# Performance work log

Hardware: AMD Instinct MI355X
Metric: run time of the kernel (lower is better)

Reference implementation:

```python
"""Hybrid bidirectional encoder trunk (Hymba-style parallel head groups), 4 layers.

Each layer:  x += W_out [ gnorm(PoolMixer) | gnorm(MLA) | gnorm(Hyena) ] ( of W_in rmsnorm(x) )
             x += W_down( silu(dwconv3(gate)) * value ),  [gate|value] = W_up rmsnorm(x)
The same parameter arrays are applied to two request batches:
  x_prompt (BATCH, SEQ, D_MODEL)        -> y_prompt (BATCH, SEQ, D_MODEL)
  x_sample (DEC_BATCH, DEC_SEQ, D_MODEL) -> y_sample (DEC_BATCH, DEC_SEQ, D_MODEL)
All token mixers are bidirectional (no causal masks, centred windows, two-sided filters).
"""
import math
import jax, jax.numpy as jnp
from jax import lax

D_MODEL = 2048
BATCH = 8
SEQ = 2048
DEPTH = 4
DEC_BATCH = 16
DEC_SEQ = 2048

D_MIX = D_MODEL
POOL_DIM = D_MIX // 4
POOL_WINDOWS = (2, 4, 8, 16)
POOL_GROUP = POOL_DIM // len(POOL_WINDOWS)
MLA_HEADS = 8
QK_NOPE = 128
QK_ROPE = 64
QK_HEAD = QK_NOPE + QK_ROPE
V_HEAD = 128
MLA_DIM = MLA_HEADS * V_HEAD
Q_LORA = D_MODEL // 4
KV_LORA = D_MODEL // 8
ROPE_THETA = 10000.0
Q_BLOCK = 128
HY_DIM = D_MIX - POOL_DIM - MLA_DIM
HY_ORDER = 2
N_BANDS = 8
N_POS_FEAT = 1 + 2 * N_BANDS
FILT_HIDDEN = 64
HY_FAST_DECAY = 0.3
HY_SLOW_DECAY = 1.5
HY_DECAY_TARGET = 1e-2
D_FF = 5632
NORM_EPS = 1e-6
D_IN = POOL_DIM + Q_LORA + KV_LORA + QK_ROPE + (HY_ORDER + 1) * HY_DIM


def _rms_norm(x, g):
    xf = x.astype(jnp.float32)
    y = xf * lax.rsqrt(jnp.mean(xf * xf, axis=-1, keepdims=True) + NORM_EPS)
    return (y * g.astype(jnp.float32)).astype(x.dtype)


def _dwconv3(x, w, b):
    xp = jnp.pad(x, ((0, 0), (1, 1), (0, 0)))
    return xp[:, :-2] * w[0] + xp[:, 1:-1] * w[1] + xp[:, 2:] * w[2] + b


def _pool_mixer(u, pool_w, pool_scale):
    B, L, _ = u.shape
    uf = u.astype(jnp.float32)
    csum = jnp.concatenate([jnp.zeros((B, 1, POOL_DIM), jnp.float32), jnp.cumsum(uf, axis=1)], axis=1)
    pos = jnp.arange(L)
    outs = []
    for g, w in enumerate(POOL_WINDOWS):
        half = w // 2
        lo = jnp.maximum(pos - half, 0)
        hi = jnp.minimum(pos + half, L)
        sl = slice(g * POOL_GROUP, (g + 1) * POOL_GROUP)
        cg = csum[..., sl]
        mean = (cg[:, hi] - cg[:, lo]) / (hi - lo).astype(jnp.float32)[:, None]
        pooled = (mean - uf[..., sl]).astype(u.dtype)
        outs.append(pooled @ pool_w[g])
    return jnp.concatenate(outs, axis=-1) * pool_scale


def _rope(x, L):
    freqs = ROPE_THETA ** (-jnp.arange(0, QK_ROPE, 2, dtype=jnp.float32) / QK_ROPE)
    ang = jnp.arange(L, dtype=jnp.float32)[:, None] * freqs[None, :]
    cos = jnp.cos(ang)[None, :, None, :]
    sin = jnp.sin(ang)[None, :, None, :]
    xf = x.astype(jnp.float32)
    x1, x2 = xf[..., :QK_ROPE // 2], xf[..., QK_ROPE // 2:]
    return jnp.concatenate([x1 * cos - x2 * sin, x1 * sin + x2 * cos], axis=-1).astype(x.dtype)


def _mla(c_q, c_kv, k_pe, q_norm_g, w_uq, kv_norm_g, w_ukv, qh_g, kh_g):
    B, L, _ = c_q.shape
    q = (_rms_norm(c_q, q_norm_g) @ w_uq).reshape(B, L, MLA_HEADS, QK_HEAD)
    kv = (_rms_norm(c_kv, kv_norm_g) @ w_ukv).reshape(B, L, MLA_HEADS, QK_NOPE + V_HEAD)
    k_nope, v = kv[..., :QK_NOPE], kv[..., QK_NOPE:]
    k = jnp.concatenate([k_nope, jnp.broadcast_to(k_pe[:, :, None, :], (B, L, MLA_HEADS, QK_ROPE))], axis=-1)
    q = _rms_norm(q, qh_g)
    k = _rms_norm(k, kh_g)
    q = jnp.concatenate([q[..., :QK_NOPE], _rope(q[..., QK_NOPE:], L)], axis=-1)
    k = jnp.concatenate([k[..., :QK_NOPE], _rope(k[..., QK_NOPE:], L)], axis=-1)
    scale = QK_HEAD ** -0.5
    nblk = L // Q_BLOCK
    qb = q.reshape(B, nblk, Q_BLOCK, MLA_HEADS, QK_HEAD).transpose(1, 0, 2, 3, 4)

    def attend(q_blk):
        s = jnp.einsum('bqhd,bkhd->bhqk', q_blk, k, preferred_element_type=jnp.float32) * scale
        p = jax.nn.softmax(s, axis=-1).astype(v.dtype)
        return jnp.einsum('bhqk,bkhd->bqhd', p, v)

    o = lax.map(attend, qb)
    return o.transpose(1, 0, 2, 3, 4).reshape(B, L, MLA_DIM)


def _hyena_filter(L, w1, b1, freq, w2, b2, w3, b3):
    f32 = jnp.float32
    t = jnp.linspace(0.0, 1.0, L, dtype=f32)[:, None]
    w = 2.0 * math.pi * jnp.arange(L, dtype=f32)[:, None] / L
    bands = jnp.linspace(1e-4, N_BANDS - 1, N_BANDS, dtype=f32)[None, :]
    z = jnp.concatenate([t, jnp.cos(bands * w), -jnp.sin(bands * w)], axis=-1)
    fr = freq.astype(f32)
    h = jnp.sin(fr * (z @ w1.astype(f32) + b1.astype(f32)))
    h = jnp.sin(fr * (h @ w2.astype(f32) + b2.astype(f32)))
    h = (h @ w3.astype(f32) + b3.astype(f32)).reshape(L, 2, HY_DIM)
    max_decay = math.log(HY_DECAY_TARGET) / HY_FAST_DECAY
    min_decay = math.log(HY_DECAY_TARGET) / HY_SLOW_DECAY
    deltas = jnp.linspace(min_decay, max_decay, HY_DIM, dtype=f32)
    h = h * jnp.exp(-t * jnp.abs(deltas))[:, None, :]
    return jnp.concatenate([h[:, 0], jnp.zeros((1, HY_DIM), f32), h[:0:-1, 1]], axis=0)


def _hyena(u, conv_w, conv_b, bias, w1, b1, freq, w2, b2, w3, b3):
    B, L, _ = u.shape
    u = _dwconv3(u, conv_w, conv_b)
    x0, x1, v = u[..., :HY_DIM], u[..., HY_DIM:2 * HY_DIM], u[..., 2 * HY_DIM:]
    z = (v * x1).astype(jnp.float32)
    kern = _hyena_filter(L, w1, b1, freq, w2, b2, w3, b3)
    K = jnp.fft.rfft(kern, n=2 * L, axis=0)
    Z = jnp.fft.rfft(z, n=2 * L, axis=1)
    y = jnp.fft.irfft(Z * K[None], n=2 * L, axis=1)[:, :L] + z * bias.astype(jnp.float32)
    return (y * x0.astype(jnp.float32)).astype(u.dtype)


def _layer(x, attn_norm_g, w_in, pool_w, pool_scale, mla_q_norm_g, mla_w_uq, mla_kv_norm_g, mla_w_ukv,
           mla_q_head_norm_g, mla_k_head_norm_g, hy_conv_w, hy_conv_b, hy_filt_w1, hy_filt_b1, hy_filt_freq,
           hy_filt_w2, hy_filt_b2, hy_filt_w3, hy_filt_b3, hy_bias, grp_norm_g, w_out, ffn_norm_g, ffn_w_up,
           ffn_conv_w, ffn_conv_b, ffn_w_down):
    h = _rms_norm(x, attn_norm_g)
    proj = h @ w_in
    o0 = POOL_DIM
    o1 = o0 + Q_LORA
    o2 = o1 + KV_LORA
    o3 = o2 + QK_ROPE
    y_a = _pool_mixer(proj[..., :o0], pool_w, pool_scale)
    y_b = _mla(proj[..., o0:o1], proj[..., o1:o2], proj[..., o2:o3], mla_q_norm_g, mla_w_uq,
               mla_kv_norm_g, mla_w_ukv, mla_q_head_norm_g, mla_k_head_norm_g)
    y_c = _hyena(proj[..., o3:], hy_conv_w, hy_conv_b, hy_bias, hy_filt_w1, hy_filt_b1, hy_filt_freq,
                 hy_filt_w2, hy_filt_b2, hy_filt_w3, hy_filt_b3)
    mixed = jnp.concatenate([
        _rms_norm(y_a, grp_norm_g[:POOL_DIM]),
        _rms_norm(y_b, grp_norm_g[POOL_DIM:POOL_DIM + MLA_DIM]),
        _rms_norm(y_c, grp_norm_g[POOL_DIM + MLA_DIM:]),
    ], axis=-1)
    x = x + (mixed @ w_out).astype(x.dtype)
    h = _rms_norm(x, ffn_norm_g)
    up = h @ ffn_w_up
    gate = _dwconv3(up[..., :D_FF], ffn_conv_w, ffn_conv_b)
    act = jax.nn.silu(gate) * up[..., D_FF:]
    return x + (act @ ffn_w_down).astype(x.dtype)


def setup_inputs(seed: int = 0) -> dict:
    key = jax.random.key(seed)
    k = jax.random.split(key, 32)

    def nrm(i, shape, scale):
        return jax.random.normal(k[i], shape, jnp.float32) * scale

    def gain(i, shape):
        return 1.0 + nrm(i, shape, 0.02)

    L_ = DEPTH
    return {
        'x_prompt': nrm(0, (BATCH, SEQ, D_MODEL), 1.0),
        'x_sample': nrm(1, (DEC_BATCH, DEC_SEQ, D_MODEL), 1.0),
        'attn_norm_g': gain(2, (L_, D_MODEL)),
        'w_in': nrm(3, (L_, D_MODEL, D_IN), D_MODEL ** -0.5),
        'pool_w': nrm(4, (L_, len(POOL_WINDOWS), POOL_GROUP, POOL_GROUP), POOL_GROUP ** -0.5),
        'pool_scale': 1.0 + nrm(5, (L_, POOL_DIM), 0.1),
        'mla_q_norm_g': gain(6, (L_, Q_LORA)),
        'mla_w_uq': nrm(7, (L_, Q_LORA, MLA_HEADS * QK_HEAD), Q_LORA ** -0.5),
        'mla_kv_norm_g': gain(8, (L_, KV_LORA)),
        'mla_w_ukv': nrm(9, (L_, KV_LORA, MLA_HEADS * (QK_NOPE + V_HEAD)), KV_LORA ** -0.5),
        'mla_q_head_norm_g': gain(10, (L_, QK_HEAD)),
        'mla_k_head_norm_g': gain(11, (L_, QK_HEAD)),
        'hy_conv_w': nrm(12, (L_, 3, (HY_ORDER + 1) * HY_DIM), 3 ** -0.5),
        'hy_conv_b': nrm(13, (L_, (HY_ORDER + 1) * HY_DIM), 0.02),
        'hy_filt_w1': nrm(14, (L_, N_POS_FEAT, FILT_HIDDEN), N_POS_FEAT ** -0.5),
        'hy_filt_b1': nrm(15, (L_, FILT_HIDDEN), 0.1),
        'hy_filt_freq': 1.0 + nrm(16, (L_, FILT_HIDDEN), 0.1),
        'hy_filt_w2': nrm(17, (L_, FILT_HIDDEN, FILT_HIDDEN), FILT_HIDDEN ** -0.5),
        'hy_filt_b2': nrm(18, (L_, FILT_HIDDEN), 0.1),
        'hy_filt_w3': nrm(19, (L_, FILT_HIDDEN, 2 * HY_DIM), 0.1 * FILT_HIDDEN ** -0.5),
        'hy_filt_b3': nrm(20, (L_, 2 * HY_DIM), 0.01),
        'hy_bias': nrm(21, (L_, HY_DIM), 0.5),
        'grp_norm_g': gain(22, (L_, D_MIX)),
        'w_out': nrm(23, (L_, D_MIX, D_MODEL), D_MIX ** -0.5),
        'ffn_norm_g': gain(24, (L_, D_MODEL)),
        'ffn_w_up': nrm(25, (L_, D_MODEL, 2 * D_FF), D_MODEL ** -0.5),
        'ffn_conv_w': nrm(26, (L_, 3, D_FF), 3 ** -0.5),
        'ffn_conv_b': nrm(27, (L_, D_FF), 0.02),
        'ffn_w_down': nrm(28, (L_, D_FF, D_MODEL), D_FF ** -0.5),
    }


def reference(x_prompt, x_sample, attn_norm_g, w_in, pool_w, pool_scale, mla_q_norm_g, mla_w_uq,
              mla_kv_norm_g, mla_w_ukv, mla_q_head_norm_g, mla_k_head_norm_g, hy_conv_w, hy_conv_b,
              hy_filt_w1, hy_filt_b1, hy_filt_freq, hy_filt_w2, hy_filt_b2, hy_filt_w3, hy_filt_b3, hy_bias,
              grp_norm_g, w_out, ffn_norm_g, ffn_w_up, ffn_conv_w, ffn_conv_b, ffn_w_down):
    layer_params = (attn_norm_g, w_in, pool_w, pool_scale, mla_q_norm_g, mla_w_uq, mla_kv_norm_g, mla_w_ukv,
                    mla_q_head_norm_g, mla_k_head_norm_g, hy_conv_w, hy_conv_b, hy_filt_w1, hy_filt_b1,
                    hy_filt_freq, hy_filt_w2, hy_filt_b2, hy_filt_w3, hy_filt_b3, hy_bias, grp_norm_g, w_out,
                    ffn_norm_g, ffn_w_up, ffn_conv_w, ffn_conv_b, ffn_w_down)

    def run(x):
        for l in range(DEPTH):
            x = _layer(x, *[p[l] for p in layer_params])
        return x

    y_prompt = run(x_prompt)
    y_sample = run(x_sample)
    return (y_prompt, y_sample)
```

## Files before the change

### kernel.hip

```cpp
#include <hip/hip_runtime.h>
#include <cstdio>
#include <cstdint>
__device__ __forceinline__ int opq(int x) { asm volatile("" : "+v"(x)); return x; }
__device__ __forceinline__ int opq_s(int x) { asm volatile("" : "+s"(x)); return x; }
namespace pg8 {
#define PG8_LAS __attribute__((address_space(3)))
typedef unsigned short bf16_t;
typedef short bf16x8 __attribute__((ext_vector_type(8)));
typedef float f32x4 __attribute__((ext_vector_type(4)));
typedef unsigned u32x4 __attribute__((ext_vector_type(4)));
typedef int i32x4 __attribute__((ext_vector_type(4)));
template <bool I8> struct AccSel { typedef f32x4 T; }; template <> struct AccSel<true> { typedef i32x4 T; };
constexpr int BM = 256, BK = 64, HALF = 128, HTB = HALF * BK * 2  , STAGE_BYTES = 8 * HTB, NXCD = 8, WGM = 8;

__host__ __device__ __forceinline__ int lds_byte(int r, int c) { const int st = (r >> 4) * 2 + (c >> 5), rr = r & 15, cc = c & 31, ob = rr * 64 + cc * 2; return st * 1024 + (ob ^ (((ob >> 9) & 1) << 5)); }
__host__ __device__ __forceinline__ void stage_rc(int b, int& R, int& C) { const int st = b / 1024, sb = b % 1024, swz = sb ^ (((sb >> 9) & 1) << 5); R = (st >> 1) * 16 + swz / 64; C = (st & 1) * 32 + (swz % 64) / 2; }
__host__ __device__ __forceinline__ int perm32(int rho) { const int n = rho >> 4, i = rho & 15; return 8 * (i >> 2) + 4 * n + (i & 3); }

struct Unit { int pm, pn; };
struct Gemm { const bf16_t* A; const bf16_t* Bt; int M, N, K, lda; };

struct StaticOrder {
    int nM, nN, nwg, G, c;
    __host__ __device__ void init(int M, int N, int G_, int c_) { nM = M / BM; nN = N / BM; nwg = nM * nN; G = G_; c = c_; }
    __host__ __device__ bool next(int i, Unit& u) const {
        const long L = (long)i * G + c; if (L >= nwg) return false;
        int wgid = (int)L; { const int q = nwg / NXCD, r = nwg % NXCD, xcd = wgid % NXCD, off = wgid / NXCD; wgid = (xcd < r ? xcd * (q + 1) : r * (q + 1) + (xcd - r) * q) + off; }
        const int nig = WGM * nN, gid = wgid / nig, fm = gid * WGM, gsz = (nM - fm) < WGM ? (nM - fm) : WGM;
        u.pm = fm + ((wgid % nig) % gsz); u.pn = (wgid % nig) / gsz; return true;
    }
    __device__ __forceinline__ void a_ready(const Unit&) const {}
    __device__ __forceinline__ void done(const Unit&) const {}
};

__device__ __forceinline__ unsigned cvt_pk_bf16(float lo, float hi) { unsigned r; asm volatile("v_cvt_pk_bf16_f32 %0, %1, %2" : "=v"(r) : "v"(lo), "v"(hi)); return r; }

__device__ __forceinline__ float dpp_ror1(float v) { return __builtin_bit_cast(float, __builtin_amdgcn_update_dpp(0, __builtin_bit_cast(int, v), 0x121, 0xF, 0xF, false)); }
__device__ __forceinline__ float dpp_ror15(float v) { return __builtin_bit_cast(float, __builtin_amdgcn_update_dpp(0, __builtin_bit_cast(int, v), 0x12F, 0xF, 0xF, false)); }
__device__ __forceinline__ unsigned dpp_swap1(unsigned v) { return (unsigned)__builtin_amdgcn_update_dpp(0, (int)v, 0xB1, 0xF, 0xF, false); }
struct LineOffs { unsigned o0, o1; bool odd; };
__device__ __forceinline__ LineOffs line_offs(unsigned lo, int pitch, int fr) { LineOffs L; L.odd = fr & 1; L.o0 = L.odd ? lo - (unsigned)pitch + 32u : lo; L.o1 = L.odd ? lo + 32u : lo + (unsigned)pitch; return L; }
__device__ __forceinline__ void store_lines(bf16_t* base, const LineOffs& L, u32x4 a, u32x4 b) {
    const u32x4 snd = L.odd ? a : b; u32x4 rcv;
    rcv.x = dpp_swap1(snd.x); rcv.y = dpp_swap1(snd.y); rcv.z = dpp_swap1(snd.z); rcv.w = dpp_swap1(snd.w);
    *(u32x4*)(base + L.o0) = L.odd ? rcv : a;
    *(u32x4*)(base + L.o1) = L.odd ? b : rcv;
}
struct EpiBf16 {
    static constexpr bool PERM = true;
    bf16_t* O; int ldc; const float* rstd; int kvscatter;
    int norm_pn; PG8_LAS float* red; float eps;
    float* ssq_out; int ssq_pn0;
    const float* cscale; int pn_skip_from, pn_skip;
    float* ssq_kpe_out; int kpe_pn;
    const bf16_t* kpe_src; int kpe_ld; const float* rope; const float* kgain; const float* ssq_kpe_in; int pos_mask;
    __device__ __forceinline__ void operator()(f32x4 (&acc)[2][2][4][2], const Unit& u, int wr, int wc, int fr, int fq) const {
        const int pno = (u.pn >= pn_skip_from) ? u.pn + pn_skip : u.pn;
        bf16_t* Ot = O + (size_t)(u.pm * BM) * ldc + (kvscatter ? u.pn * 320 : pno * BM);
        const int wcol = kvscatter ? (wc < 2 ? wc * 64 : 64 + wc * 64) : wc * 64;
        const LineOffs L = line_offs((unsigned)((wr * 64 + fr) * ldc + wcol + 8 * fq), ldc, fr); const int row0 = u.pm * BM + wr * 64 + fr;
        float rsv[8];
#pragma unroll
        for (int i = 0; i < 8; ++i) rsv[i] = rstd ? rstd[row0 + (i >> 2) * HALF + (i & 3) * 16] : 1.0f;
        if (u.pn == norm_pn) {
#pragma unroll
            for (int ai = 0; ai < 2; ++ai)
#pragma unroll
                for (int m = 0; m < 4; ++m) { const float rs = rsv[ai * 4 + m]; float s = 0.f;
#pragma unroll
                    for (int bj = 0; bj < 2; ++bj) { acc[ai][bj][m][0] *= rs; acc[ai][bj][m][1] *= rs; const f32x4 a = acc[ai][bj][m][0], b = acc[ai][bj][m][1];
                        s += ((a[0] * a[0] + a[1] * a[1]) + (a[2] * a[2] + a[3] * a[3])) + ((b[0] * b[0] + b[1] * b[1]) + (b[2] * b[2] + b[3] * b[3])); }
                    s += __shfl_xor(s, 16); s += __shfl_xor(s, 32); if (fq == 0) red[(ai * HALF + wr * 64 + m * 16 + fr) * 4 + wc] = s; }
            asm volatile("s_waitcnt lgkmcnt(0)" ::: "memory"); __builtin_amdgcn_s_barrier(); asm volatile("" ::: "memory");
#pragma unroll
            for (int ai = 0; ai < 2; ++ai)
#pragma unroll
                for (int m = 0; m < 4; ++m) { const f32x4 p = *(const PG8_LAS f32x4*)(red + (ai * HALF + wr * 64 + m * 16 + fr) * 4); const float rs = 1.0f / __builtin_sqrtf(((p[0] + p[1]) + (p[2] + p[3])) * (1.0f / 256.0f) + eps);
                    u32x4 w[2];
#pragma unroll
                    for (int bj = 0; bj < 2; ++bj) { const f32x4 v0 = acc[ai][bj][m][0] * rs, v1 = acc[ai][bj][m][1] * rs;
                        w[bj].x = cvt_pk_bf16(v0[0], v0[1]); w[bj].y = cvt_pk_bf16(v0[2], v0[3]); w[bj].z = cvt_pk_bf16(v1[0], v1[1]); w[bj].w = cvt_pk_bf16(v1[2], v1[3]); }
                    store_lines(Ot + (size_t)((ai * HALF + m * 16) * ldc), L, w[0], w[1]);
                    asm volatile("" ::: "memory"); }
            return;
        }
        if (kpe_src != nullptr) {
            const int frl = opq(fr);
            if (wc < 2) {
#pragma unroll
                for (int ai = 0; ai < 2; ++ai)
#pragma unroll
                    for (int m = 0; m < 4; ++m) { float s = 0.f;
#pragma unroll
                        for (int bj = 0; bj < 2; ++bj) { const f32x4 a = acc[ai][bj][m][0], b = acc[ai][bj][m][1];
                            s += ((a[0] * a[0] + a[1] * a[1]) + (a[2] * a[2] + a[3] * a[3])) + ((b[0] * b[0] + b[1] * b[1]) + (b[2] * b[2] + b[3] * b[3])); }
                        s += __shfl_xor(s, 16); s += __shfl_xor(s, 32); if (fq == 0) red[(ai * HALF + wr * 64 + m * 16 + frl) * 2 + wc] = s; }
            }
            asm volatile("s_waitcnt lgkmcnt(0)" ::: "memory"); __builtin_amdgcn_s_barrier(); asm volatile("" ::: "memory");
            typedef float f32x2 __attribute__((ext_vector_type(2)));
            if (wc < 2) {
#pragma unroll
                for (int ai = 0; ai < 2; ++ai)
#pragma unroll
                    for (int m = 0; m < 4; ++m) { const int rl = ai * HALF + wr * 64 + m * 16 + frl; const f32x2 p = *(const PG8_LAS f32x2*)(red + rl * 2);
                        const float sk = 1.0f / __builtin_sqrtf(((p[0] + p[1]) + ssq_kpe_in[u.pm * BM + rl]) * (1.0f / 192.0f) + eps);
                        u32x4 w[2];
#pragma unroll
                        for (int bj = 0; bj < 2; ++bj) { const float* kgp = kgain + wc * 64 + bj * 32 + 8 * fq;
                            const f32x4 v0 = acc[ai][bj][m][0] * sk * *(const f32x4*)kgp, v1 = acc[ai][bj][m][1] * sk * *(const f32x4*)(kgp + 4);
                            w[bj].x = cvt_pk_bf16(v0[0], v0[1]); w[bj].y = cvt_pk_bf16(v0[2], v0[3]); w[bj].z = cvt_pk_bf16(v1[0], v1[1]); w[bj].w = cvt_pk_bf16(v1[2], v1[3]); }
                        store_lines(Ot + (size_t)((ai * HALF + m * 16) * ldc), L, w[0], w[1]);
                        asm volatile("" ::: "memory"); }
            } else {
#pragma unroll
                for (int ai = 0; ai < 2; ++ai)
#pragma unroll
                    for (int m = 0; m < 4; ++m) { u32x4 w[2];
#pragma unroll
                        for (int bj = 0; bj < 2; ++bj) { const f32x4 v0 = acc[ai][bj][m][0], v1 = acc[ai][bj][m][1];
                            w[bj].x = cvt_pk_bf16(v0[0], v0[1]); w[bj].y = cvt_pk_bf16(v0[2], v0[3]); w[bj].z = cvt_pk_bf16(v1[0], v1[1]); w[bj].w = cvt_pk_bf16(v1[2], v1[3]); }
                        store_lines(Ot + (size_t)((ai * HALF + m * 16) * ldc), L, w[0], w[1]);
                        asm volatile("" ::: "memory"); }
                __builtin_amdgcn_sched_barrier(0);
                const int ai2 = wc - 2;
                const f32x4 ga0 = *(const f32x4*)(kgain + 128 + 8 * fq), ga1 = *(const f32x4*)(kgain + 132 + 8 * fq), gb0 = *(const f32x4*)(kgain + 160 + 8 * fq), gb1 = *(const f32x4*)(kgain + 164 + 8 * fq);
                const float ga[8] = {ga0[0], ga0[1], ga0[2], ga0[3], ga1[0], ga1[1], ga1[2], ga1[3]}, gb[8] = {gb0[0], gb0[1], gb0[2], gb0[3], gb1[0], gb1[1], gb1[2], gb1[3]};
#pragma unroll 1
                for (int m = 0; m < 4; ++m) { const int rl = ai2 * HALF + wr * 64 + m * 16 + frl, grow = u.pm * BM + rl; const f32x2 p = *(const PG8_LAS f32x2*)(red + rl * 2);
                    const float sk = 1.0f / __builtin_sqrtf(((p[0] + p[1]) + ssq_kpe_in[grow]) * (1.0f / 192.0f) + eps);
                    const u32x4 ra = *(const u32x4*)(kpe_src + (size_t)grow * kpe_ld + 8 * fq), rb = *(const u32x4*)(kpe_src + (size_t)grow * kpe_ld + 32 + 8 * fq);
                    const float* rp = rope + (size_t)(grow & pos_mask) * 64 + 8 * fq;
                    const f32x4 c0 = *(const f32x4*)rp, c1 = *(const f32x4*)(rp + 4), s0 = *(const f32x4*)(rp + 32), s1 = *(const f32x4*)(rp + 36);
                    const float cs[8] = {c0[0], c0[1], c0[2], c0[3], c1[0], c1[1], c1[2], c1[3]}, sn[8] = {s0[0], s0[1], s0[2], s0[3], s1[0], s1[1], s1[2], s1[3]};
                    const unsigned wa[4] = {ra.x, ra.y, ra.z, ra.w}, wb[4] = {rb.x, rb.y, rb.z, rb.w}; float oa[8], ob[8];
#pragma unroll
                    for (int i = 0; i < 8; ++i) { const unsigned ua = wa[i >> 1], ub = wb[i >> 1];
                        const float xa = __builtin_bit_cast(float, (i & 1) ? (ua & 0xffff0000u) : (ua << 16)) * sk * ga[i], xb = __builtin_bit_cast(float, (i & 1) ? (ub & 0xffff0000u) : (ub << 16)) * sk * gb[i];
                        oa[i] = xa * cs[i] - xb * sn[i]; ob[i] = xb * cs[i] + xa * sn[i]; }
                    u32x4 qa, qb; qa.x = cvt_pk_bf16(oa[0], oa[1]); qa.y = cvt_pk_bf16(oa[2], oa[3]); qa.z = cvt_pk_bf16(oa[4], oa[5]); qa.w = cvt_pk_bf16(oa[6], oa[7]);
                    qb.x = cvt_pk_bf16(ob[0], ob[1]); qb.y = cvt_pk_bf16(ob[2], ob[3]); qb.z = cvt_pk_bf16(ob[4], ob[5]); qb.w = cvt_pk_bf16(ob[6], ob[7]);
                    bf16_t* kp = O + (size_t)grow * ldc + u.pn * 320 + 128 + 8 * fq; *(u32x4*)kp = qa; *(u32x4*)(kp + 32) = qb; }
            }
            return;
        }
        const bool want_ssq = (ssq_out != nullptr && (unsigned)(u.pn - ssq_pn0) < 2u) || (ssq_kpe_out != nullptr && u.pn == kpe_pn);
        f32x4 csc[2][2];
        if (cscale) {
#pragma unroll
            for (int bj = 0; bj < 2; ++bj)
#pragma unroll
                for (int n = 0; n < 2; ++n) csc[bj][n] = *(const f32x4*)(cscale + u.pn * BM + wc * 64 + bj * 32 + 8 * fq + 4 * n);
        }
#pragma unroll
        for (int ai = 0; ai < 2; ++ai)
#pragma unroll
            for (int m = 0; m < 4; ++m) { const float rs = rsv[ai * 4 + m];
                u32x4 w[2]; float s = 0.f;
#pragma unroll
                for (int bj = 0; bj < 2; ++bj) { f32x4 v0 = acc[ai][bj][m][0] * rs, v1 = acc[ai][bj][m][1] * rs;
                    if (cscale) { v0 *= csc[bj][0]; v1 *= csc[bj][1]; }
                    s += ((v0[0] * v0[0] + v0[1] * v0[1]) + (v0[2] * v0[2] + v0[3] * v0[3])) + ((v1[0] * v1[0] + v1[1] * v1[1]) + (v1[2] * v1[2] + v1[3] * v1[3]));
                    w[bj].x = cvt_pk_bf16(v0[0], v0[1]); w[bj].y = cvt_pk_bf16(v0[2], v0[3]); w[bj].z = cvt_pk_bf16(v1[0], v1[1]); w[bj].w = cvt_pk_bf16(v1[2], v1[3]); }
                store_lines(Ot + (size_t)((ai * HALF + m * 16) * ldc), L, w[0], w[1]);
                if (want_ssq) { s += __shfl_xor(s, 16); s += __shfl_xor(s, 32);
                    if (fq == 0) { if (ssq_kpe_out != nullptr && u.pn == kpe_pn) { if (wc == 0) ssq_kpe_out[row0 + ai * HALF + m * 16] = s; } else ssq_out[(size_t)(row0 + ai * HALF + m * 16) * 8 + (u.pn - ssq_pn0) * 4 + wc] = s; } }
                asm volatile("" ::: "memory"); }
    }
};
struct EpiResid16 {
    static constexpr bool PERM = true;
    const bf16_t* base; bf16_t* xo; float* out; int ldc; float* ssqp; int f32out;
    __device__ __forceinline__ static void addx(const u32x4 b, const f32x4 a0, const f32x4 a1, f32x4& x0, f32x4& x1) {
        x0[0] = __builtin_bit_cast(float, b.x << 16) + a0[0]; x0[1] = __builtin_bit_cast(float, b.x & 0xffff0000u) + a0[1]; x0[2] = __builtin_bit_cast(float, b.y << 16) + a0[2]; x0[3] = __builtin_bit_cast(float, b.y & 0xffff0000u) + a0[3];
        x1[0] = __builtin_bit_cast(float, b.z << 16) + a1[0]; x1[1] = __builtin_bit_cast(float, b.z & 0xffff0000u) + a1[1]; x1[2] = __builtin_bit_cast(float, b.w << 16) + a1[2]; x1[3] = __builtin_bit_cast(float, b.w & 0xffff0000u) + a1[3]; }
    __device__ __forceinline__ void operator()(f32x4 (&acc)[2][2][4][2], const Unit& u, int wr, int wc, int fr, int fq) const {
        const size_t tb = (size_t)(u.pm * BM) * ldc + u.pn * BM;
        const bf16_t* bs = base + tb;
        const unsigned lo = (unsigned)((wr * 64 + fr) * ldc + wc * 64 + 8 * fq);
        if (f32out != 0) {
            float* op = out + tb;
#pragma unroll
            for (int ai = 0; ai < 2; ++ai)
#pragma unroll
                for (int m = 0; m < 4; ++m) { const unsigned off = lo + (unsigned)((ai * HALF + m * 16) * ldc);
#pragma unroll
                    for (int bj = 0; bj < 2; ++bj) { const u32x4 b = *(const u32x4*)(bs + off + bj * 32); f32x4 x0, x1; addx(b, acc[ai][bj][m][0], acc[ai][bj][m][1], x0, x1);
                        *(f32x4*)(op + off + bj * 32) = x0; *(f32x4*)(op + off + bj * 32 + 4) = x1; }
                    asm volatile("" ::: "memory"); }
            return;
        }
        bf16_t* xp = xo + tb; const LineOffs L = line_offs(lo, ldc, fr);
#pragma unroll
        for (int aim = 0; aim < 4; ++aim) { const int ai = aim >> 1, mp = aim & 1;
            u32x4 bv[2][2];
#pragma unroll
            for (int mm = 0; mm < 2; ++mm)
#pragma unroll
                for (int bj = 0; bj < 2; ++bj) bv[mm][bj] = *(const u32x4*)(bs + lo + (unsigned)((ai * HALF + (2 * mp + mm) * 16) * ldc) + bj * 32);
#pragma unroll
            for (int mm = 0; mm < 2; ++mm) { const int m = 2 * mp + mm; float s = 0.f; u32x4 wv[2];
#pragma unroll
                for (int bj = 0; bj < 2; ++bj) { f32x4 x0, x1; addx(bv[mm][bj], acc[ai][bj][m][0], acc[ai][bj][m][1], x0, x1);
                    wv[bj].x = cvt_pk_bf16(x0[0], x0[1]); wv[bj].y = cvt_pk_bf16(x0[2], x0[3]); wv[bj].z = cvt_pk_bf16(x1[0], x1[1]); wv[bj].w = cvt_pk_bf16(x1[2], x1[3]);
                    s += ((x0[0] * x0[0] + x0[1] * x0[1]) + (x0[2] * x0[2] + x0[3] * x0[3])) + ((x1[0] * x1[0] + x1[1] * x1[1]) + (x1[2] * x1[2] + x1[3] * x1[3])); }
                store_lines(xp + (size_t)((ai * HALF + m * 16) * ldc), L, wv[0], wv[1]);
                s += __shfl_xor(s, 16); s += __shfl_xor(s, 32); if (fq == 0) ssqp[(size_t)(u.pm * BM + wr * 64 + fr + ai * HALF + m * 16) * 32 + u.pn * 4 + wc] = s; }
            asm volatile("" ::: "memory"); }
    }
};
__device__ __forceinline__ float silu_f(float x) { return x * __builtin_amdgcn_rcpf(1.0f + __builtin_amdgcn_exp2f(-1.4426950408889634f * x)); }
struct EpiGate {
    static constexpr bool PERM = true;
    bf16_t* act; int ldact; float* edge; const float* cw; const float* cb; int dff; PG8_LAS float* halo; const float* rstd; const unsigned* wmaxc;
    __device__ __forceinline__ void operator()(f32x4 (&acc)[2][2][4][2], const Unit& u, int wr, int wc, int fr, int fq) const {
        const int lane = fq * 16 + fr; const int colL = wc * 32 + 8 * fq; const int colG = u.pn * HALF + colL;
        f32x4 csc[2][2];
#pragma unroll
        for (int bj = 0; bj < 2; ++bj)
#pragma unroll
            for (int n = 0; n < 2; ++n) { const u32x4 mb = *(const u32x4*)(wmaxc + bj * dff + colG + 4 * n);
                csc[bj][n] = (f32x4){__builtin_bit_cast(float, mb.x), __builtin_bit_cast(float, mb.y), __builtin_bit_cast(float, mb.z), __builtin_bit_cast(float, mb.w)} * (1.0f / 127.0f); }
#pragma unroll
        for (int ai = 0; ai < 2; ++ai)
#pragma unroll
            for (int m = 0; m < 4; ++m) { const float rs = rstd[u.pm * BM + ai * HALF + wr * 64 + m * 16 + fr];
#pragma unroll
                for (int bj = 0; bj < 2; ++bj) { acc[ai][bj][m][0] *= csc[bj][0] * rs; acc[ai][bj][m][1] *= csc[bj][1] * rs; } }
#pragma unroll
        for (int ai = 0; ai < 2; ++ai) { const int q = 2 * ai + wr;
            if (fr == 0) { *(PG8_LAS f32x4*)(halo + (q * 2 + 0) * 128 + colL) = acc[ai][0][0][0]; *(PG8_LAS f32x4*)(halo + (q * 2 + 0) * 128 + colL + 4) = acc[ai][0][0][1]; }
            if (fr == 15) { *(PG8_LAS f32x4*)(halo + (q * 2 + 1) * 128 + colL) = acc[ai][0][3][0]; *(PG8_LAS f32x4*)(halo + (q * 2 + 1) * 128 + colL + 4) = acc[ai][0][3][1]; } }
        asm volatile("s_waitcnt lgkmcnt(0)" ::: "memory"); __builtin_amdgcn_s_barrier(); asm volatile("" ::: "memory");
        bf16_t* actp = act + (size_t)(u.pm * BM) * ldact + colG; const unsigned rlo = (unsigned)((wr * 64 + fr) * ldact);
#pragma unroll
        for (int ai = 0; ai < 2; ++ai) { const int q = 2 * ai + wr;
            typedef unsigned u32x2 __attribute__((ext_vector_type(2)));
            u32x2 pk[4][2];
#pragma unroll
            for (int n = 0; n < 2; ++n) {
                const f32x4 w0 = *(const f32x4*)(cw + colG + 4 * n), w1 = *(const f32x4*)(cw + dff + colG + 4 * n), w2 = *(const f32x4*)(cw + 2 * dff + colG + 4 * n), bb = *(const f32x4*)(cb + colG + 4 * n);
                f32x4 ht = *(PG8_LAS f32x4*)(halo + ((q > 0 ? q - 1 : 0) * 2 + 1) * 128 + colL + 4 * n), hb = *(PG8_LAS f32x4*)(halo + ((q < 3 ? q + 1 : 3) * 2 + 0) * 128 + colL + 4 * n);
                if (q == 0) ht = ht * 0.f; if (q == 3) hb = hb * 0.f;
                f32x4 pre[4];
#pragma unroll
                for (int j = 0; j < 4; ++j) {
                    float g[4], rr[4], rl[4];
#pragma unroll
                    for (int m = 0; m < 4; ++m) { g[m] = acc[ai][0][m][n][j]; rr[m] = dpp_ror1(g[m]); rl[m] = dpp_ror15(g[m]); }
#pragma unroll
                    for (int m = 0; m < 4; ++m) {
                        const float up = (fr > 0) ? rr[m] : (m > 0 ? rr[m > 0 ? m - 1 : 0] : ht[j]);
                        const float dn = (fr < 15) ? rl[m] : (m < 3 ? rl[m < 3 ? m + 1 : 3] : hb[j]);
                        pre[m][j] = w0[j] * up + w1[j] * g[m] + w2[j] * dn + bb[j];
                    }
                }
                if (q == 0 && fr == 0) { float* e = edge + (size_t)((u.pm * 2 + 0) * 3) * dff + colG + 4 * n;
                    *(f32x4*)(e) = acc[ai][0][0][n]; *(f32x4*)(e + dff) = pre[0]; *(f32x4*)(e + 2 * dff) = acc[ai][1][0][n]; }
                if (q == 3 && fr == 15) { float* e = edge + (size_t)((u.pm * 2 + 1) * 3) * dff + colG + 4 * n;
                    *(f32x4*)(e) = acc[ai][0][3][n]; *(f32x4*)(e + dff) = pre[3]; *(f32x4*)(e + 2 * dff) = acc[ai][1][3][n]; }
#pragma unroll
                for (int m = 0; m < 4; ++m) { const f32x4 v = acc[ai][1][m][n];
                    pk[m][n].x = cvt_pk_bf16(silu_f(pre[m][0]) * v[0], silu_f(pre[m][1]) * v[1]); pk[m][n].y = cvt_pk_bf16(silu_f(pre[m][2]) * v[2], silu_f(pre[m][3]) * v[3]); }
            }
#pragma unroll
            for (int m = 0; m < 4; ++m) { u32x4 w; w.x = pk[m][0].x; w.y = pk[m][0].y; w.z = pk[m][1].x; w.w = pk[m][1].y;
                *(u32x4*)(actp + rlo + (unsigned)((ai * HALF + m * 16) * ldact)) = w; }
        }
    }
};

template <class Epi, class Sched, bool I8 = false>
__device__ __forceinline__ void gemm_phase(PG8_LAS unsigned char* lds, const Gemm g, const Sched& S, const Epi& E) {
    typedef typename AccSel<I8>::T acc_t;
    const int tid = opq(threadIdx.x), wid = __builtin_amdgcn_readfirstlane(tid >> 6), lane = tid & 63, wr = wid >> 2, wc = wid & 3, fr = lane & 15, fq = lane >> 4;
    const int K = g.K, nt = K / BK, lda = g.lda;
    unsigned voffA[2], voffB[2];
#pragma unroll
    for (int i = 0; i < 2; ++i) { int R, C; stage_rc(tid * 16 + i * 8192, R, C); const int Rb = Epi::PERM ? (64 * (R >> 5) + perm32(R & 31)) : R;
        voffA[i] = (unsigned)(R * lda + C) * 2u; voffB[i] = (unsigned)(Rb * K + C) * 2u; }
    const size_t kstep = (size_t)(BK * 2);
    const size_t hstepA = (size_t)HALF * lda * 2, hstepB = (size_t)(Epi::PERM ? 32 : HALF) * K * 2;
    const size_t tstepA = 2 * hstepA, tstepB = (size_t)BM * K * 2;
    const unsigned ldsw = (unsigned)wid * 1024u;
    const int aoff = lds_byte(wr * 64 + fr, fq * 8), boff = lds_byte(wc * 32 + fr, fq * 8);
#define PG8_SA(b, h) (((b) * 2 + (h)) * HTB)
#define PG8_SB(b, h) ((4 + (b) * 2 + (h)) * HTB)
#define PG8_STAGE(bufoff, gbase, voff) do { _Pragma("unroll") for (int _i = 0; _i < 2; ++_i) \
        __builtin_amdgcn_global_load_lds((const unsigned*)((const char*)(gbase) + (voff)[_i]), (PG8_LAS unsigned*)(lds + (bufoff) + ldsw + _i * 8192), 16, 0, 0); } while (0)
#define PG8_LDA(dst, b, h) do { _Pragma("unroll") for (int m = 0; m < 4; ++m) _Pragma("unroll") for (int k = 0; k < 2; ++k) dst[m][k] = *(const PG8_LAS bf16x8*)(lds + PG8_SA(b, h) + aoff + m * 2048 + k * 1024); } while (0)
#define PG8_LDB(dst, b, h) do { _Pragma("unroll") for (int n = 0; n < 2; ++n) _Pragma("unroll") for (int k = 0; k < 2; ++k) dst[n][k] = *(const PG8_LAS bf16x8*)(lds + PG8_SB(b, h) + boff + n * 2048 + k * 1024); } while (0)
#define PG8_MMA(ai, bj, At, Bt) do { __builtin_amdgcn_s_setprio(1); _Pragma("unroll") for (int m = 0; m < 4; ++m) _Pragma("unroll") for (int n = 0; n < 2; ++n) _Pragma("unroll") for (int k = 0; k < 2; ++k) { \
        if constexpr (I8) acc[ai][bj][m][n] = __builtin_amdgcn_mfma_i32_16x16x64_i8(__builtin_bit_cast(i32x4, Bt[n][k]), __builtin_bit_cast(i32x4, At[m][k]), acc[ai][bj][m][n], 0, 0, 0); \
        else acc[ai][bj][m][n] = __builtin_amdgcn_mfma_f32_16x16x32_bf16(Bt[n][k], At[m][k], acc[ai][bj][m][n], 0, 0, 0); } __builtin_amdgcn_s_setprio(0); } while (0)
#define PG8_WAIT_V(n) asm volatile("s_waitcnt vmcnt(" #n ")" ::: "memory")
#define PG8_WAIT_L(n) asm volatile("s_waitcnt lgkmcnt(" #n ")" ::: "memory")
#define PG8_BAR __builtin_amdgcn_s_barrier()
#define PG8_SCHED __builtin_amdgcn_sched_barrier(0)
    Unit cur, nxt; int ui = 0;
    if (!S.next(0, cur)) return;
    acc_t acc[2][2][4][2];
{ float zf = 0.f; asm volatile("" : "+v"(zf));
    #pragma unroll
    for (int a = 0; a < 2; ++a)
#pragma unroll
        for (int b = 0; b < 2; ++b)
#pragma unroll
            for (int m = 0; m < 4; ++m)
#pragma unroll
                for (int n = 0; n < 2; ++n) acc[a][b][m][n] = __builtin_bit_cast(acc_t, (f32x4){zf, zf, zf, zf}); }
    bf16x8 At[4][2], B0[2][2], B1[2][2];
    const char* cA = (const char*)g.A + (size_t)cur.pm * tstepA; const char* cB = (const char*)g.Bt + (size_t)cur.pn * tstepB;
    S.a_ready(cur);
    PG8_STAGE(PG8_SB(0, 0), cB, voffB); PG8_STAGE(PG8_SB(0, 1), cB + hstepB, voffB); PG8_STAGE(PG8_SA(0, 0), cA, voffA); PG8_STAGE(PG8_SA(0, 1), cA + hstepA, voffA);
    if (wr == 1) PG8_BAR;
    PG8_WAIT_V(2); PG8_BAR;
    PG8_STAGE(PG8_SB(1, 0), cB + kstep, voffB); PG8_STAGE(PG8_SA(1, 0), cA + kstep, voffA); PG8_STAGE(PG8_SB(1, 1), cB + hstepB + kstep, voffB);
    PG8_WAIT_V(6); PG8_BAR;
    for (;;) {
        const bool has_next = S.next(ui + 1, nxt);
        const char* nA = has_next ? (const char*)g.A + (size_t)nxt.pm * tstepA : cA; const char* nB = has_next ? (const char*)g.Bt + (size_t)nxt.pn * tstepB : cB;
#pragma unroll 1
        for (int t = 0; t < nt; t += 2) {
            const bool last = (t == nt - 2);
            const char* a1 = cA + (size_t)(t + 1) * kstep;
            const char* a2 = last ? nA : cA + (size_t)(t + 2) * kstep; const char* b2 = last ? nB : cB + (size_t)(t + 2) * kstep;
            const char* a3 = a2 + kstep; const char* b3 = b2 + kstep;
            if (last && has_next) S.a_ready(nxt);
            PG8_LDB(B0, 0, 0); PG8_LDB(B1, 0, 1); PG8_SCHED; PG8_LDA(At, 0, 0); PG8_STAGE(PG8_SA(1, 1), a1 + hstepA, voffA);
            PG8_WAIT_V(8); PG8_WAIT_L(0); PG8_BAR; PG8_MMA(0, 0, At, B0); PG8_MMA(0, 1, At, B1); PG8_BAR; PG8_SCHED;
            PG8_LDA(At, 0, 1); PG8_STAGE(PG8_SB(0, 0), b2, voffB); PG8_STAGE(PG8_SB(0, 1), b2 + hstepB, voffB); PG8_STAGE(PG8_SA(0, 0), a2, voffA);
            PG8_WAIT_V(8); PG8_WAIT_L(0); PG8_BAR; PG8_MMA(1, 0, At, B0); PG8_MMA(1, 1, At, B1); PG8_BAR; PG8_SCHED;
            PG8_LDB(B0, 1, 0); PG8_LDB(B1, 1, 1); PG8_SCHED; PG8_LDA(At, 1, 0); PG8_STAGE(PG8_SA(0, 1), a2 + hstepA, voffA);
            PG8_WAIT_V(8); PG8_WAIT_L(0); PG8_BAR; PG8_MMA(0, 0, At, B0); PG8_MMA(0, 1, At, B1); PG8_BAR; PG8_SCHED;
            PG8_LDA(At, 1, 1); PG8_STAGE(PG8_SB(1, 0), b3, voffB); PG8_STAGE(PG8_SB(1, 1), b3 + hstepB, voffB); PG8_STAGE(PG8_SA(1, 0), a3, voffA);
            PG8_WAIT_V(8); PG8_WAIT_L(0); PG8_BAR; PG8_MMA(1, 0, At, B0); PG8_MMA(1, 1, At, B1); PG8_BAR; PG8_SCHED;
        }
        if (wr == 0) PG8_BAR;
        if constexpr (I8) { f32x4 accf[2][2][4][2];
#pragma unroll
            for (int a = 0; a < 2; ++a)
#pragma unroll
                for (int b = 0; b < 2; ++b)
#pragma unroll
                    for (int m = 0; m < 4; ++m)
#pragma unroll
                        for (int n = 0; n < 2; ++n) accf[a][b][m][n] = __builtin_convertvector(acc[a][b][m][n], f32x4);
            E(accf, cur, wr, wc, fr, fq); }
        else E(acc, cur, wr, wc, fr, fq);
        S.done(cur);
        if (!has_next) break;
{ float zf = 0.f; asm volatile("" : "+v"(zf));
        #pragma unroll
        for (int a = 0; a < 2; ++a)
#pragma unroll
            for (int b = 0; b < 2; ++b)
#pragma unroll
                for (int m = 0; m < 4; ++m)
#pragma unroll
                    for (int n = 0; n < 2; ++n) acc[a][b][m][n] = __builtin_bit_cast(acc_t, (f32x4){zf, zf, zf, zf}); }
        cur = nxt; cA = nA; cB = nB; ++ui;
        if (wr == 1) PG8_BAR;
    }
    PG8_WAIT_V(0);
    PG8_BAR;
#undef PG8_SA
#undef PG8_SB
#undef PG8_STAGE
#undef PG8_LDA
#undef PG8_LDB
#undef PG8_MMA
#undef PG8_WAIT_V
#undef PG8_WAIT_L
#undef PG8_BAR
#undef PG8_SCHED
}
}
namespace at {
using bf16 = unsigned short;
using bf16x8 = __attribute__((ext_vector_type(8))) short;
using s16x4  = __attribute__((ext_vector_type(4))) short;
using f32x16 = __attribute__((ext_vector_type(16))) float;
using u32x4  = __attribute__((ext_vector_type(4))) unsigned;
using f32x4  = __attribute__((ext_vector_type(4))) float;
constexpr int DQK = 192, DV = 128, KVBLK = 64, NW = 8, QBLK = 32;
constexpr float SCALE = 0.07216878364870322f;
constexpr float THR = 8.f;
constexpr int LDQ = 1536, LDK = 2560, LDO = 2048;
constexpr int SHM_V = KVBLK * DV * 2, SHM_K = 12 * 2080;
constexpr int QR_OFF = 2 * SHM_V + 2 * SHM_K + NW * 64 * 4;
constexpr int SHM_ATTN = QR_OFF + NW * 4096;
#define SBAR() __builtin_amdgcn_sched_barrier(0)
constexpr int KPL = 2080;
__host__ __device__ __forceinline__ int k_st(int row, int c) { return (c >> 1) * KPL + row * 32 + (((c & 1) ^ ((row >> 3) & 1)) << 4); }
__host__ __device__ __forceinline__ int k_rd_base(int r32, int hi) { return r32 * 32 + ((hi ^ ((r32 >> 3) & 1)) << 4); }
__device__ __forceinline__ int crow(int r, int hi) { return (r & 3) + 8 * (r >> 2) + 4 * hi; }
__device__ __forceinline__ unsigned cvtpk(float lo, float hi) { unsigned r; asm volatile("v_cvt_pk_bf16_f32 %0, %1, %2" : "=v"(r) : "v"(lo), "v"(hi)); return r; }

__device__ __forceinline__ void partialSM(f32x16& p0, f32x16& p1, float& m_reg, float& mn, float& alpha) {
  constexpr float C = 1.0f;
  float pmax = p0[0];
#pragma unroll
  for (int r = 1; r < 16; ++r) pmax = fmaxf(pmax, p0[r]);
#pragma unroll
  for (int r = 0; r < 16; ++r) pmax = fmaxf(pmax, p1[r]);
  { auto rr = __builtin_amdgcn_permlane32_swap(__float_as_uint(pmax), __float_as_uint(pmax), false, false);
    pmax = fmaxf(__uint_as_float(rr[0]), __uint_as_float(rr[1])); }
  if (__builtin_expect(__all(pmax - m_reg <= THR * 1.4426950408889634f), 1)) { mn = m_reg; alpha = 1.f; }
  else { mn = fmaxf(m_reg, pmax); alpha = __builtin_amdgcn_exp2f((m_reg - mn) * C); m_reg = mn; }
  float mnC = -mn * C;
#pragma unroll
  for (int r = 0; r < 16; ++r) p0[r] = fmaf(p0[r], C, mnC);
#pragma unroll
  for (int r = 0; r < 16; ++r) p1[r] = fmaf(p1[r], C, mnC);
#pragma unroll
  for (int r = 0; r < 16; ++r) p0[r] = __builtin_amdgcn_exp2f(p0[r]);
}
__device__ __forceinline__ void partialSM_fast(f32x16& p0, f32x16& p1, float negMC) {
  (void)negMC; (void)p1;
#pragma unroll
  for (int r = 0; r < 16; ++r) p0[r] = __builtin_amdgcn_exp2f(p0[r]);
}
__device__ __forceinline__ void finishSM(f32x16& p0, f32x16& p1, float alpha, float& l_reg, bf16x8& pa0, bf16x8& pa1, bf16x8& pa2, bf16x8& pa3) {
#pragma unroll
  for (int r = 0; r < 16; ++r) p1[r] = __builtin_amdgcn_exp2f(p1[r]);
  float ps = 0;
#pragma unroll
  for (int r = 0; r < 16; ++r) ps += p0[r];
#pragma unroll
  for (int r = 0; r < 16; ++r) ps += p1[r];
  { auto rr = __builtin_amdgcn_permlane32_swap(__float_as_uint(ps), __float_as_uint(ps), false, false);
    ps = __uint_as_float(rr[0]) + __uint_as_float(rr[1]); }
  l_reg = l_reg * alpha + ps;
#define PK4(P, BASE, OUT) do { unsigned a0 = cvtpk(P[BASE + 0], P[BASE + 1]), a1 = cvtpk(P[BASE + 2], P[BASE + 3]);   \
    unsigned b0 = cvtpk(P[BASE + 4], P[BASE + 5]), b1 = cvtpk(P[BASE + 6], P[BASE + 7]);                              \
    auto r0 = __builtin_amdgcn_permlane32_swap(a0, b0, false, false); auto r1 = __builtin_amdgcn_permlane32_swap(a1, b1, false, false); \
    u32x4 w = {r0[0], r1[0], r0[1], r1[1]}; OUT = *reinterpret_cast<bf16x8*>(&w); } while (0)
  PK4(p0, 0, pa0); PK4(p0, 8, pa1); PK4(p1, 0, pa2); PK4(p1, 8, pa3);
#undef PK4
}
template <int OFF> __device__ __forceinline__ bf16x8 k_read(int kb) {
  bf16x8 r; asm volatile("ds_read_b128 %0, %1 offset:%2" : "=v"(r) : "v"(kb), "i"(OFF) : "memory"); return r;
}
__device__ __forceinline__ void qkt(f32x16& p0, f32x16& p1, int kb, const bf16x8* qr, int qb) {
  p0 = f32x16{}; p1 = f32x16{};
#define QK1(d0) { const bf16x8 b0 = *(const __attribute__((address_space(3))) bf16x8*)(kb + d0 * KPL), b1 = *(const __attribute__((address_space(3))) bf16x8*)(kb + d0 * KPL + 1024); \
    p0 = __builtin_amdgcn_mfma_f32_32x32x16_bf16(b0, qr[d0], p0, 0, 0, 0); p1 = __builtin_amdgcn_mfma_f32_32x32x16_bf16(b1, qr[d0], p1, 0, 0, 0); }
#define QK2(d0) { const bf16x8 b0 = *(const __attribute__((address_space(3))) bf16x8*)(kb + d0 * KPL), b1 = *(const __attribute__((address_space(3))) bf16x8*)(kb + d0 * KPL + 1024); \
    const bf16x8 qf = *(const __attribute__((address_space(3))) bf16x8*)(qb + (d0 - 8) * 1024); \
    p0 = __builtin_amdgcn_mfma_f32_32x32x16_bf16(b0, qf, p0, 0, 0, 0); p1 = __builtin_amdgcn_mfma_f32_32x32x16_bf16(b1, qf, p1, 0, 0, 0); }
  QK1(0) QK1(1) QK1(2) QK1(3) QK1(4) QK1(5) QK1(6) QK1(7) QK2(8) QK2(9) QK2(10) QK2(11)
#undef QK1
#undef QK2
}
__host__ __device__ __forceinline__ int v_st(int k, int c) { const int kk = (k & ~0xC) | ((k & 4) << 1) | ((k & 8) >> 1); return ((kk >> 3) * 4 + (c >> 5)) * 512 + ((kk & 7) * 32 + (c & 31)) * 2; }
__device__ __forceinline__ int v_rd_base(int lane) { return ((lane & 3) << 3) | (((lane >> 2) & 3) << 6) | (((lane >> 4) & 1) << 5) | (((lane >> 5) & 1) << 8); }
constexpr int v_rd_off(int d0, int ks, int half) { return d0 * 512 + ks * 4096 + half * 2048; }
template <int OFF> __device__ __forceinline__ s16x4 tr_read(int vb) {
  s16x4 r; asm volatile("ds_read_b64_tr_b16 %0, %1 offset:%2" : "=&v"(r) : "v"(vb), "i"(OFF) : "memory"); return r;
}
template <int D0> __device__ __forceinline__ void pv_one(f32x16& od, int vb, bf16x8 pa0, bf16x8 pa1, bf16x8 pa2, bf16x8 pa3) {
  const s16x4 l0 = tr_read<v_rd_off(D0, 0, 0)>(vb), h0 = tr_read<v_rd_off(D0, 0, 1)>(vb), l1 = tr_read<v_rd_off(D0, 1, 0)>(vb), h1 = tr_read<v_rd_off(D0, 1, 1)>(vb);
  const s16x4 l2 = tr_read<v_rd_off(D0, 2, 0)>(vb), h2 = tr_read<v_rd_off(D0, 2, 1)>(vb), l3 = tr_read<v_rd_off(D0, 3, 0)>(vb), h3 = tr_read<v_rd_off(D0, 3, 1)>(vb);
  asm volatile("s_waitcnt lgkmcnt(0)" ::: "memory"); SBAR();
#define PK(L, H) (bf16x8){L[0], L[1], L[2], L[3], H[0], H[1], H[2], H[3]}
  od = __builtin_amdgcn_mfma_f32_32x32x16_bf16(pa0, PK(l0, h0), od, 0, 0, 0);
  od = __builtin_amdgcn_mfma_f32_32x32x16_bf16(pa1, PK(l1, h1), od, 0, 0, 0);
  od = __builtin_amdgcn_mfma_f32_32x32x16_bf16(pa2, PK(l2, h2), od, 0, 0, 0);
  od = __builtin_amdgcn_mfma_f32_32x32x16_bf16(pa3, PK(l3, h3), od, 0, 0, 0);
#undef PK
}
__device__ __forceinline__ void pv_d0(f32x16* o, int vb, bf16x8 pa0, bf16x8 pa1, bf16x8 pa2, bf16x8 pa3) {
  pv_one<0>(o[0], vb, pa0, pa1, pa2, pa3); pv_one<1>(o[1], vb, pa0, pa1, pa2, pa3); pv_one<2>(o[2], vb, pa0, pa1, pa2, pa3); pv_one<3>(o[3], vb, pa0, pa1, pa2, pa3);
}

template <bool FAST>
__device__ __forceinline__ void attn_unit(const float negMC, const bf16* __restrict__ Qb, const bf16* __restrict__ Kh, const bf16* __restrict__ Vh, bf16* __restrict__ Ob, int seq, char* lds,
                                          const float* __restrict__ ssqcq, const float* __restrict__ qg, const float* __restrict__ rope0) {
  const int tid = opq(threadIdx.x), wid = tid >> 6, lane = tid & 63, r32 = lane & 31, hi = lane >> 5;
  char* V_lds = lds; char* K_lds = lds + 2 * SHM_V;
  float* ws = (float*)(lds + 2 * SHM_V + 2 * SHM_K) + wid * 64; float* li_l = ws; float* al_l = ws + 32;
  float m_reg = -1e30f, l_reg = 0; f32x16 o[4] = {}; bf16x8 qr[8];
  const bf16* Qw = Qb + (unsigned)((wid * QBLK + r32) * LDQ + hi * 8);
  const int qb0 = (int)(uintptr_t)lds + QR_OFF + wid * 4096 + k_rd_base(r32, hi);
  { const int row = wid * QBLK + r32;
    bf16x8 raw[12];
#pragma unroll
    for (int d0 = 0; d0 < 12; ++d0) raw[d0] = *reinterpret_cast<const bf16x8*>(Qw + d0 * 16);
    const f32x4 pa = *(const f32x4*)(ssqcq + row * 8), pb = *(const f32x4*)(ssqcq + row * 8 + 4);
    const float rq = 1.0f / __builtin_sqrtf((((pa.x + pa.y) + (pa.z + pa.w)) + ((pb.x + pb.y) + (pb.z + pb.w))) * (1.f / 512.f) + 1e-6f);
    float ss = 0.f;
#pragma unroll
    for (int d0 = 0; d0 < 12; ++d0)
#pragma unroll
      for (int i = 0; i < 8; ++i) { const float x = __builtin_bit_cast(float, (unsigned)(unsigned short)raw[d0][i] << 16); ss += x * x; }
    ss += __shfl_xor(ss, 32);
    const float sc = (rq * (SCALE * 1.4426950408889634f)) / __builtin_sqrtf(ss * (rq * rq) * (1.f / 192.f) + 1e-6f);
#define QX(d0, i) (__builtin_bit_cast(float, (unsigned)(unsigned short)raw[d0][i] << 16) * sc)
#pragma unroll
    for (int d0 = 0; d0 < 8; ++d0) { const f32x4 g0 = *(const f32x4*)(qg + 16 * d0 + 8 * hi), g1 = *(const f32x4*)(qg + 16 * d0 + 8 * hi + 4);
      u32x4 w = {cvtpk(QX(d0, 0) * g0.x, QX(d0, 1) * g0.y), cvtpk(QX(d0, 2) * g0.z, QX(d0, 3) * g0.w), cvtpk(QX(d0, 4) * g1.x, QX(d0, 5) * g1.y), cvtpk(QX(d0, 6) * g1.z, QX(d0, 7) * g1.w)};
      qr[d0] = *reinterpret_cast<bf16x8*>(&w); }
#pragma unroll
    for (int t = 0; t < 2; ++t) { const int da = 8 + t, db = 10 + t, j0 = 16 * t + 8 * hi;
      const float* rp = rope0 + row * 64 + j0;
      const f32x4 c0 = *(const f32x4*)rp, c1 = *(const f32x4*)(rp + 4), s0 = *(const f32x4*)(rp + 32), s1 = *(const f32x4*)(rp + 36);
      const f32x4 ga0 = *(const f32x4*)(qg + 16 * da + 8 * hi), ga1 = *(const f32x4*)(qg + 16 * da + 8 * hi + 4), gb0 = *(const f32x4*)(qg + 16 * db + 8 * hi), gb1 = *(const f32x4*)(qg + 16 * db + 8 * hi + 4);
      const float cs[8] = {c0.x, c0.y, c0.z, c0.w, c1.x, c1.y, c1.z, c1.w}, sn[8] = {s0.x, s0.y, s0.z, s0.w, s1.x, s1.y, s1.z, s1.w};
      const float ga[8] = {ga0.x, ga0.y, ga0.z, ga0.w, ga1.x, ga1.y, ga1.z, ga1.w}, gb[8] = {gb0.x, gb0.y, gb0.z, gb0.w, gb1.x, gb1.y, gb1.z, gb1.w};
      float oa[8], ob[8];
#pragma unroll
      for (int i = 0; i < 8; ++i) { const float xa = QX(da, i) * ga[i], xb = QX(db, i) * gb[i]; oa[i] = xa * cs[i] - xb * sn[i]; ob[i] = xb * cs[i] + xa * sn[i]; }
      u32x4 wa = {cvtpk(oa[0], oa[1]), cvtpk(oa[2], oa[3]), cvtpk(oa[4], oa[5]), cvtpk(oa[6], oa[7])}, wb = {cvtpk(ob[0], ob[1]), cvtpk(ob[2], ob[3]), cvtpk(ob[4], ob[5]), cvtpk(ob[6], ob[7])};
      *(__attribute__((address_space(3))) bf16x8*)(qb0 + (da - 8) * 1024) = *reinterpret_cast<bf16x8*>(&wa);
      *(__attribute__((address_space(3))) bf16x8*)(qb0 + (db - 8) * 1024) = *reinterpret_cast<bf16x8*>(&wb); }
#undef QX
  }
  const int sr = tid >> 4, sc = (tid & 15) * 8, vst0 = v_st(sr, sc), vst1 = v_st(32 + sr, sc);
  unsigned koff[3]; int kst[3];
#pragma unroll
  for (int i = 0; i < 3; ++i) { const int q = tid + 512 * i; koff[i] = (unsigned)((q / 24) * LDK + (q % 24) * 8); kst[i] = k_st(q / 24, q % 24); }
  const unsigned voff0 = (unsigned)(sr * LDK + sc), voff1 = (unsigned)((32 + sr) * LDK + sc);
  const int vb0 = (int)(uintptr_t)V_lds + v_rd_base(lane); const int kb0 = (int)(uintptr_t)K_lds + k_rd_base(r32, hi);
  struct { bf16x8 vs0, vs1, ks0, ks1, ks2; } sr_[1];
#define SLOAD(i, k0) do { const bf16* vt = Vh + (size_t)(k0) * LDK; const bf16* kt = Kh + (size_t)(k0) * LDK; \
    sr_[i].vs0 = *(const bf16x8*)(vt + voff0); sr_[i].vs1 = *(const bf16x8*)(vt + voff1); \
    sr_[i].ks0 = *(const bf16x8*)(kt + koff[0]); sr_[i].ks1 = *(const bf16x8*)(kt + koff[1]); sr_[i].ks2 = *(const bf16x8*)(kt + koff[2]); } while (0)
#define SWRITE(b, i) do { *(bf16x8*)(V_lds + (b) * SHM_V + vst0) = sr_[i].vs0; *(bf16x8*)(V_lds + (b) * SHM_V + vst1) = sr_[i].vs1; \
    *(bf16x8*)(K_lds + (b) * SHM_K + kst[0]) = sr_[i].ks0; *(bf16x8*)(K_lds + (b) * SHM_K + kst[1]) = sr_[i].ks1; *(bf16x8*)(K_lds + (b) * SHM_K + kst[2]) = sr_[i].ks2; } while (0)
#define SWAIT() do { if constexpr (SDEPTH == 2) asm volatile("s_waitcnt vmcnt(5)" ::: "memory"); else asm volatile("s_waitcnt vmcnt(0)" ::: "memory"); } while (0)
#define RESC(a) do { if (__any((a) < 1.f)) { if (hi == 0) al_l[r32] = (a); asm volatile("s_waitcnt lgkmcnt(0)" ::: "memory"); \
    _Pragma("unroll") for (int d = 0; d < 4; ++d) _Pragma("unroll") for (int r = 0; r < 16; ++r) o[d][r] *= al_l[crow(r, hi)]; } } while (0)
  f32x16 pA0, pA1, pB0, pB1; float mnA, mnB, alA, alB; bf16x8 pa0, pa1, pa2, pa3; const int NT = seq / KVBLK;
#define PSM(P0, P1, MN, AL) do { if constexpr (FAST) { partialSM_fast(P0, P1, negMC); AL = 1.f; } else partialSM(P0, P1, m_reg, MN, AL); } while (0)
#define RSC(AL) do { if constexpr (!FAST) RESC(AL); } while (0)
  SLOAD(0, 0); asm volatile("s_waitcnt vmcnt(0)" ::: "memory"); SWRITE(0, 0); __syncthreads();
  qkt(pA0, pA1, kb0, qr, qb0); PSM(pA0, pA1, mnA, alA);
  SLOAD(0, KVBLK);
  asm volatile("s_waitcnt vmcnt(0)" ::: "memory"); SWRITE(1, 0); __syncthreads();
  for (int j = 1; j + 1 < NT; j += 2) {
    SBAR(); qkt(pB0, pB1, kb0 + SHM_K, qr, qb0);
    finishSM(pA0, pA1, alA, l_reg, pa0, pa1, pa2, pa3); SBAR();
    SLOAD(0, (j + 1) * KVBLK); SBAR();
    pv_d0(o, vb0, pa0, pa1, pa2, pa3); PSM(pB0, pB1, mnB, alB);
    __syncthreads(); asm volatile("s_waitcnt vmcnt(0)" ::: "memory"); SWRITE(0, 0);
    RSC(alB); __syncthreads();
    SBAR(); qkt(pA0, pA1, kb0, qr, qb0);
    finishSM(pB0, pB1, alB, l_reg, pa0, pa1, pa2, pa3); SBAR();
    SLOAD(0, (j + 2) * KVBLK); SBAR();
    pv_d0(o, vb0 + (int)SHM_V, pa0, pa1, pa2, pa3); PSM(pA0, pA1, mnA, alA);
    __syncthreads(); asm volatile("s_waitcnt vmcnt(0)" ::: "memory"); SWRITE(1, 0);
    RSC(alA); __syncthreads();
  }
  SBAR(); qkt(pB0, pB1, kb0 + SHM_K, qr, qb0);
  finishSM(pA0, pA1, alA, l_reg, pa0, pa1, pa2, pa3); SBAR();
  pv_d0(o, vb0, pa0, pa1, pa2, pa3); PSM(pB0, pB1, mnB, alB);
  __syncthreads(); RSC(alB);
  finishSM(pB0, pB1, alB, l_reg, pa0, pa1, pa2, pa3); SBAR();
  pv_d0(o, vb0 + (int)SHM_V, pa0, pa1, pa2, pa3);
  if (hi == 0) li_l[r32] = l_reg; asm volatile("s_waitcnt lgkmcnt(0)" ::: "memory");
  bf16* Ow = Ob + (unsigned)(wid * QBLK * LDO + r32);
#pragma unroll
  for (int r = 0; r < 16; ++r) { const int orow = crow(r, hi); const float rl = __builtin_amdgcn_rcpf(li_l[orow]);
#pragma unroll
    for (int d0 = 0; d0 < 4; ++d0) { const unsigned w = cvtpk(o[d0][r] * rl, 0.f); Ow[(unsigned)(orow * LDO + d0 * 32)] = (bf16)(w & 0xffffu); } }
  __syncthreads();
#undef SLOAD
#undef SWRITE
#undef SWAIT
#undef RESC
#undef PSM
#undef RSC
}
}
namespace hy {
#define HY_LAS __attribute__((address_space(3)))
typedef unsigned short bf16;
typedef short bf16x8 __attribute__((ext_vector_type(8)));
typedef float f32x16 __attribute__((ext_vector_type(16)));
typedef unsigned u32x2 __attribute__((ext_vector_type(2)));
typedef unsigned u32x4 __attribute__((ext_vector_type(4)));
constexpr int L = 2048, NB = 24, CH = 512;
constexpr int RFS = 4112;
constexpr int ZROW = 4112;
constexpr int ZL_BYTES = NB * ZROW;
constexpr int RCS = 8256;
constexpr int RC_OFF = ZL_BYTES;
constexpr int HY_LDS_BYTES = RC_OFF + 4 * RCS;
__device__ __forceinline__ unsigned cvtpk(float lo, float hi) { unsigned r; asm volatile("v_cvt_pk_bf16_f32 %0, %1, %2" : "=v"(r) : "v"(lo), "v"(hi)); return r; }
__host__ __device__ __forceinline__ int frag_base(int tw, int r, int h) { const int a = (4 - (r & 3)) & 3; return RC_OFF + a * RCS + 2 * (2048 - tw - r + 8 * h - a); }
__host__ __device__ __forceinline__ int zfrag_base(int r, int h) { return (r < NB ? r : NB - 1) * ZROW + 16 * h; }

__device__ __forceinline__ bf16x8 ld_frag(HY_LAS unsigned char* lds, int off) {
    const u32x2 lo = *(const HY_LAS u32x2*)(lds + off), hi = *(const HY_LAS u32x2*)(lds + off + 8);
    u32x4 w = {lo.x, lo.y, hi.x, hi.y}; return *reinterpret_cast<bf16x8*>(&w);
}
__device__ __forceinline__ bf16x8 ld_b128(HY_LAS unsigned char* lds, int off) { return *(const HY_LAS bf16x8*)(lds + off); }

__device__ __forceinline__ void conv_unit(HY_LAS unsigned char* lds, const bf16* __restrict__ ZT, const bf16* __restrict__ RF, bf16* __restrict__ YC, int c, int half) {
    const int tid = opq(threadIdx.x), wid = tid >> 6, lane = tid & 63, r = lane & 31, h = lane >> 5;
    { const u32x4* src = (const u32x4*)(ZT + (size_t)c * NB * L);
#pragma unroll
      for (int i = 0; i < 12; ++i) { const int q = tid + 512 * i; const u32x4 v = src[q]; *(HY_LAS u32x4*)(lds + (q >> 8) * ZROW + (q & 255) * 16) = v; } }
    { const bf16* rf = RF + (size_t)c * RFS;
      for (int ch = tid; ch < RFS / 8; ch += 512) {
          const u32x4 v = *(const u32x4*)(rf + ch * 8); const unsigned w[4] = {v.x, v.y, v.z, v.w};
#pragma unroll
          for (int j = 0; j < 8; ++j) { const unsigned short e = (unsigned short)((w[j >> 1] >> ((j & 1) * 16)) & 0xffffu); const int idx = ch * 8 + j;
#pragma unroll
              for (int a = 0; a < 4; ++a) if (idx - a >= 0) *(HY_LAS unsigned short*)(lds + RC_OFF + a * RCS + 2 * (idx - a)) = e; } } }
    __syncthreads();
    const int tw = half * 1024 + wid * 128;
    const int fb = frag_base(tw, r, h), zb = zfrag_base(r, h);
    f32x16 acc[4] = {};
    bf16x8 S0[2], S1[2], S2[2], S3[2], Bc[2], Bn[2];
#define HY_LDG(S, d) do { S[0] = ld_frag(lds, fb + 64 * (d)); S[1] = ld_frag(lds, fb + 64 * (d) + 32); } while (0)
#define HY_LDB(Bx, n) do { Bx[0] = ld_b128(lds, zb + 64 * (n)); Bx[1] = ld_b128(lds, zb + 64 * (n) + 32); } while (0)
#define HY_MM(i, S, Bx) do { acc[i] = __builtin_amdgcn_mfma_f32_32x32x16_bf16(S[0], Bx[0], acc[i], 0, 0, 0); acc[i] = __builtin_amdgcn_mfma_f32_32x32x16_bf16(S[1], Bx[1], acc[i], 0, 0, 0); } while (0)
#define HY_ITER(n, Sa, Sb, Sc, Sd, Bcur, Bnext) do { HY_LDG(Sa, (n)); if ((n) + 1 < 64) HY_LDB(Bnext, (n) + 1); \
        HY_MM(1, Sb, Bcur); HY_MM(2, Sc, Bcur); HY_MM(3, Sd, Bcur); HY_MM(0, Sa, Bcur); } while (0)
    HY_LDG(S3, -1); HY_LDG(S2, -2); HY_LDG(S1, -3); HY_LDB(Bc, 0);
    for (int n = 0; n < 64; n += 4) {
        HY_ITER(n, S0, S3, S2, S1, Bc, Bn);
        HY_ITER(n + 1, S1, S0, S3, S2, Bn, Bc);
        HY_ITER(n + 2, S2, S1, S0, S3, Bc, Bn);
        HY_ITER(n + 3, S3, S2, S1, S0, Bn, Bc);
    }
#undef HY_LDG
#undef HY_LDB
#undef HY_MM
#undef HY_ITER
    if (r < NB) { bf16* yp = YC + ((size_t)c * NB + r) * L + tw + 4 * h;
#pragma unroll
        for (int i = 0; i < 4; ++i)
#pragma unroll
            for (int q4 = 0; q4 < 4; ++q4) { u32x2 w; w.x = cvtpk(acc[i][4 * q4 + 0], acc[i][4 * q4 + 1]); w.y = cvtpk(acc[i][4 * q4 + 2], acc[i][4 * q4 + 3]);
                *(u32x2*)(yp + 32 * i + 8 * q4) = w; } }
    __syncthreads();
}
}
constexpr int NWAVES = 8;
#ifndef MK_ONE_LAUNCH
#define MK_ONE_LAUNCH 1
#endif
constexpr int DM = 2048, NSEQ = 24, SEQ = 2048, M = NSEQ * SEQ, MP = 8 * SEQ;
constexpr int DEPTH = 4;
constexpr int DIN = 2880, DINP = 3072;
constexpr int O_CQ = 512, O_CKV = 1024, O_KPE = 1280, O_HY = 1344;
constexpr int NH = 8, NQ = 1536, NKVP = 2560, KVHS = 320;
constexpr int DFF = 5632, NUP = 11264, HYC = 512;
constexpr float EPS = 1e-6f;
constexpr int NPH = 11;
constexpr size_t WS_CTL = 0, CTL_BYTES = 1u << 20;
constexpr size_t SZ_BTIN = (size_t)DINP * DM * 2, SZ_BTUQ = (size_t)NQ * 512 * 2, SZ_BTKV = (size_t)NKVP * 256 * 2, SZ_BTOUT = (size_t)DM * DM * 2, SZ_BTUP = (size_t)NUP * DM * 2, SZ_BTDN = (size_t)DM * DFF * 2;
constexpr size_t WS_BTIN = WS_CTL + CTL_BYTES, WS_BTUQ = WS_BTIN + SZ_BTIN, WS_BTKV = WS_BTUQ + SZ_BTUQ, WS_BTOUT = WS_BTKV + SZ_BTKV, WS_BTUP = WS_BTOUT + SZ_BTOUT, WS_BTDN = WS_BTUP + SZ_BTUP;
constexpr size_t WS_RF = WS_BTDN + SZ_BTDN, SZ_RF = (size_t)HYC * hy::RFS * 2;
constexpr size_t WS_H = WS_RF + SZ_RF, SZ_H = (size_t)M * DM * 2;
constexpr size_t WS_PROJ = WS_H + SZ_H, SZ_PROJ = (size_t)M * DINP * 2;
constexpr size_t WS_Q = WS_PROJ + SZ_PROJ, SZ_Q = (size_t)M * NQ * 2;
constexpr size_t WS_KV = WS_Q + SZ_Q, SZ_KV = (size_t)M * NKVP * 2;
constexpr size_t WS_ZT = WS_KV + SZ_KV, SZ_ZT = (size_t)HYC * NSEQ * SEQ * 2;
constexpr size_t WS_X0 = WS_ZT + SZ_ZT, WS_YC = WS_X0 + SZ_ZT;
constexpr size_t WS_EDGE = WS_YC + SZ_ZT, SZ_EDGE = (size_t)(M / 256) * 2 * 3 * DFF * 4;
constexpr size_t WS_ROPE = WS_EDGE + SZ_EDGE, SZ_ROPE = (size_t)SEQ * 64 * 4;
constexpr size_t WS_SSQP = WS_ROPE + SZ_ROPE, SZ_SSQP = (size_t)M * 32 * 4;
constexpr size_t WS_RSTD = WS_SSQP + SZ_SSQP, SZ_RSTD = (size_t)M * 4;
constexpr size_t WS_XQ = WS_RSTD + SZ_RSTD, SZ_XQ = (size_t)M * DM;
constexpr size_t WS_SSQCQ = WS_XQ + SZ_XQ, SZ_SSQCQ = (size_t)M * 8 * 4;
constexpr int NINQ = 2048;
constexpr size_t WS_BTINQ = WS_SSQCQ + SZ_SSQCQ, SZ_BTINQ = (size_t)NINQ * DM;
constexpr size_t WS_CSIN = WS_BTINQ + SZ_BTINQ, SZ_CSIN = (size_t)NINQ * 4;
constexpr size_t WS_RSTDQ = WS_CSIN + SZ_CSIN, SZ_RSTDQ = (size_t)M * 4;
constexpr size_t WS_SSQKPE = WS_RSTDQ + SZ_RSTDQ, SZ_SSQKPE = (size_t)M * 4;
constexpr size_t WS_END = WS_SSQKPE + SZ_SSQKPE;
constexpr size_t WS_ACT = WS_PROJ;
static_assert((size_t)M * DFF * 2 <= SZ_PROJ + SZ_Q + SZ_KV, "ACT overlay");
constexpr size_t WS_XB2 = WS_ACT + (size_t)M * DFF * 2;
static_assert(WS_XB2 + (size_t)M * DM * 2 <= WS_EDGE && WS_XB2 % 256 == 0, "XB2 overlay");
static_assert(WS_BTIN % 256 == 0 && WS_RF % 256 == 0 && WS_H % 256 == 0 && WS_PROJ % 256 == 0 && WS_Q % 256 == 0 && WS_KV % 256 == 0 && WS_ZT % 256 == 0 && WS_EDGE % 256 == 0, "alignment");
constexpr int CW_WMAXC = 65536;
constexpr int CW_WMAX = 1024;
constexpr int CW_BAR = 4096;
constexpr int RING_BYTES = 135168;
constexpr int HALO_OFF = RING_BYTES, HALO_BYTES = 4096;
constexpr int MISC_OFF = HALO_OFF + HALO_BYTES;
constexpr int LDS_BYTES = 147456;
static_assert(hy::HY_LDS_BYTES <= RING_BYTES && at::SHM_ATTN <= RING_BYTES && MISC_OFF + 256 <= LDS_BYTES, "LDS map");

#define GAS __attribute__((address_space(1)))
#define LAS __attribute__((address_space(3)))
typedef unsigned short bf16;
typedef unsigned v4u __attribute__((ext_vector_type(4)));
typedef unsigned v2u __attribute__((ext_vector_type(2)));
typedef float f32x4 __attribute__((ext_vector_type(4)));
#define LDS_WAIT() asm volatile("s_waitcnt lgkmcnt(0)" ::: "memory")
__device__ __forceinline__ unsigned f2bf(float f) { unsigned u = __builtin_bit_cast(unsigned, f); return (u + 0x7fffu + ((u >> 16) & 1u)) >> 16; }
__device__ __forceinline__ unsigned pk2(float lo, float hi) { return f2bf(lo) | (f2bf(hi) << 16); }
__device__ __forceinline__ float bf2f(unsigned short b) { return __builtin_bit_cast(float, (unsigned)b << 16); }
__device__ __forceinline__ float bflo(unsigned w) { return __builtin_bit_cast(float, w << 16); }
__device__ __forceinline__ float bfhi(unsigned w) { return __builtin_bit_cast(float, w & 0xffff0000u); }
__device__ __forceinline__ float wave_sum(float v) {
#pragma unroll
    for (int o = 1; o < 64; o <<= 1) v += __shfl_xor(v, o);
    return v;
}

#define XB_TMO      128
#define XB_XCNT(j)  (256  + 64 * (j))
#define XB_XSUB(j)  (1280 + 64 * (j))
#define XB_XGEN(j)  (2304 + 64 * (j))
#define XB_TOP      3328
#define XB_TOPGEN   3392
#define XCD_BAR_WORDS 3456
#define XB_SPIN_CAP (1u << 18)
__device__ __forceinline__ unsigned xb_ld(unsigned* p)              { return __hip_atomic_load(p, __ATOMIC_RELAXED, __HIP_MEMORY_SCOPE_AGENT); }
__device__ __forceinline__ unsigned xb_add(unsigned* p, unsigned v) { return __hip_atomic_fetch_add(p, v, __ATOMIC_RELAXED, __HIP_MEMORY_SCOPE_AGENT); }
__device__ __forceinline__ unsigned xb_xcc_id() { return (unsigned)__builtin_amdgcn_s_getreg((3 << 11) | 20) & 0xFu; }
#define XB_SPIN(cond, bar) do { unsigned _sp = 0; while (cond) { __builtin_amdgcn_s_sleep(1); \
    if ((++_sp & 255u) == 0u) { if (xb_ld(&(bar)[XB_TMO])) break; if (_sp > XB_SPIN_CAP) { atomicAdd(&(bar)[XB_TMO], 1u); break; } } } } while (0)
struct XcdBarrier { unsigned* bar; unsigned x; volatile LAS unsigned* st; };
__device__ __forceinline__ XcdBarrier xcd_barrier_post(unsigned* bar, volatile LAS unsigned* st) {
    XcdBarrier b; b.bar = bar; b.x = xb_xcc_id(); b.st = st;
    if (threadIdx.x == 0) (void)xb_add(&bar[XB_XCNT(b.x)], 1u);
    return b;
}
__device__ __forceinline__ void xcd_barrier_complete(unsigned* bar, unsigned x, unsigned& nloc, unsigned& nx) {
    const unsigned G = gridDim.x * gridDim.y * gridDim.z;
    unsigned sum, cnt, mine, sp = 0u;
    for (;;) {
        sum = 0u; cnt = 0u; mine = 0u;
#pragma unroll
        for (unsigned j = 0; j < 16; ++j) { const unsigned c = xb_ld(&bar[XB_XCNT(j)]); sum += c; cnt += (c > 0u) ? 1u : 0u; mine = (j == x) ? c : mine; }
        if (sum == G) break;
        __builtin_amdgcn_s_sleep(1);
        if ((++sp & 255u) == 0u) { if (xb_ld(&bar[XB_TMO])) break; if (sp > XB_SPIN_CAP) { atomicAdd(&bar[XB_TMO], 1u); break; } }
    }
    nloc = mine > 0u ? mine : 1u; nx = cnt > 0u ? cnt : 1u;
}
__device__ __forceinline__ void xcd_barrier(const XcdBarrier& b) {
    asm volatile("s_waitcnt vmcnt(0)" ::: "memory");
    __syncthreads();
    if (threadIdx.x == 0) {
        unsigned* bar = b.bar + opq_s(0);
        __builtin_amdgcn_s_waitcnt(0);
        unsigned nloc = b.st[0], nx = b.st[1];
        if (nloc == 0u) { xcd_barrier_complete(bar, b.x, nloc, nx); b.st[0] = nloc; b.st[1] = nx; }
        const unsigned old = xb_add(&bar[XB_XSUB(b.x)], 1u);
        const unsigned gen = old / nloc;
        if (old + 1u == (gen + 1u) * nloc) {
            __builtin_amdgcn_fence(__ATOMIC_RELEASE, "agent");
            asm volatile("s_waitcnt vmcnt(0)" ::: "memory");
            const unsigned og = xb_add(&bar[XB_TOP], 1u);
            const unsigned tg = og / nx;
            if (og + 1u == (tg + 1u) * nx) xb_add(&bar[XB_TOPGEN], 1u);
            else XB_SPIN(xb_ld(&bar[XB_TOPGEN]) == tg, bar);
            __builtin_amdgcn_fence(__ATOMIC_ACQUIRE, "agent");
            xb_add(&bar[XB_XGEN(b.x)], 1u);
            asm volatile("s_waitcnt vmcnt(0)" ::: "memory");
        } else {
            XB_SPIN(xb_ld(&bar[XB_XGEN(b.x)]) == gen, bar);
            __builtin_amdgcn_fence(__ATOMIC_ACQUIRE, "agent");
            asm volatile("s_waitcnt vmcnt(0)" ::: "memory");
        }
    }
    __syncthreads();
}

struct Frame {
    LAS unsigned char* lds;
    int tid, lane, wave, vcu, G, bx, vcu0, G0, bx0;
};
enum { I_XP = 0, I_XS, I_ANG, I_WIN, I_PW, I_PS, I_QNG, I_WUQ, I_KVNG, I_WUKV, I_QHG, I_KHG, I_HCW, I_HCB, I_FW1, I_FB1, I_FFR, I_FW2, I_FB2, I_FW3, I_FB3, I_HBIAS, I_GNG, I_WOUT, I_FNG, I_WUP, I_FCW, I_FCB, I_WDN, N_IN };
struct Args { const float* in[N_IN]; float* out; unsigned char* ws; int ph_lo, ph_hi; };
static_assert(sizeof(Args) == (N_IN + 2) * 8 + 8, "Args has no padding");

__device__ __forceinline__ void cvt_item(const float* __restrict__ W, int ldw, int K, bf16* WT, int dst_n0, int src_n0, int k0, const float* __restrict__ ks, LAS float* scr, int lane) {
#pragma unroll
    for (int i = 0; i < 32; ++i) { const int kk = 2 * i + (lane >> 5); float v = W[(size_t)(k0 + kk) * ldw + src_n0 + (lane & 31)]; if (ks) v *= ks[k0 + kk]; scr[kk * 33 + (lane & 31)] = v; }
    LDS_WAIT(); asm volatile("" ::: "memory");
    const int c = lane & 7;
#pragma unroll
    for (int j = 0; j < 4; ++j) { const int n = (lane >> 3) + 8 * j; const LAS float* s = scr + (8 * c) * 33 + n;
        v4u o; o.x = pk2(s[0 * 33], s[1 * 33]); o.y = pk2(s[2 * 33], s[3 * 33]); o.z = pk2(s[4 * 33], s[5 * 33]); o.w = pk2(s[6 * 33], s[7 * 33]);
        *(v4u*)(WT + (size_t)(dst_n0 + n) * K + k0 + 8 * c) = o; }
    LDS_WAIT(); asm volatile("" ::: "memory");
}
struct CvtTile { const float* W; const float* ks; bf16* WT; int ldw, K, src_n0, k0, ncols; int dst[4]; };
__device__ __forceinline__ void cvt_tile(Frame& F, const CvtTile& d) {
    LAS float* T = (LAS float*)F.lds;
#pragma unroll
    for (int i = 0; i < 8; ++i) { const int q = F.tid + 512 * i, row = q >> 5, c4 = q & 31;
        f32x4 v = {0.f, 0.f, 0.f, 0.f};
        if (d.src_n0 + 4 * c4 < d.ncols) v = *(const f32x4*)(d.W + (size_t)(d.k0 + row) * d.ldw + d.src_n0 + 4 * c4);
        if (d.ks) v *= d.ks[d.k0 + row];
        LAS float* t = T + row * 129 + 4 * c4; t[0] = v.x; t[1] = v.y; t[2] = v.z; t[3] = v.w; }
    __syncthreads();
#pragma unroll
    for (int i = 0; i < 4; ++i) { const int n = (F.tid >> 4) + 32 * i, kc = F.tid & 15;
        if (d.src_n0 + n < d.ncols) { const LAS float* s = T + (8 * kc) * 129 + n;
            v4u o; o.x = pk2(s[0], s[129]); o.y = pk2(s[2 * 129], s[3 * 129]); o.z = pk2(s[4 * 129], s[5 * 129]); o.w = pk2(s[6 * 129], s[7 * 129]);
            *(v4u*)(d.WT + (size_t)(d.dst[i] + (n & 31)) * d.K + d.k0 + 8 * kc) = o; } }
    __syncthreads();
}
__device__ __forceinline__ void absmax_tile(Frame& F, const float* __restrict__ W, const float* __restrict__ ks, int ldw, int src_n0, int k0, unsigned* outc) {
    LAS float* P = (LAS float*)F.lds;
    f32x4 m = {0.f, 0.f, 0.f, 0.f};
#pragma unroll
    for (int i = 0; i < 8; ++i) { const int q = F.tid + 512 * i, row = q >> 5, c4 = q & 31;
        const f32x4 v = *(const f32x4*)(W + (size_t)(k0 + row) * ldw + src_n0 + 4 * c4) * ks[k0 + row];
        m.x = fmaxf(m.x, fabsf(v.x)); m.y = fmaxf(m.y, fabsf(v.y)); m.z = fmaxf(m.z, fabsf(v.z)); m.w = fmaxf(m.w, fabsf(v.w)); }
    *(LAS f32x4*)(P + (F.tid >> 5) * 128 + 4 * (F.tid & 31)) = m;
    __syncthreads();
    if (F.tid < 128) { float c = P[F.tid];
#pragma unroll
        for (int g = 1; g < 16; ++g) c = fmaxf(c, P[g * 128 + F.tid]);
        atomicMax(outc + src_n0 + F.tid, __builtin_bit_cast(unsigned, c)); }
    __syncthreads();
}
__device__ __forceinline__ unsigned q8(float v) { const int q = (int)__builtin_rintf(v); return (unsigned)(q < -127 ? -127 : (q > 127 ? 127 : q)) & 0xffu; }
__device__ __forceinline__ void cvtq_tile(Frame& F, const float* __restrict__ W, const float* __restrict__ ks, int ldw, int K, unsigned char* WT, int src_n0, int k0, int dst0, const unsigned* __restrict__ wmaxc) {
    LAS float* T = (LAS float*)F.lds;
    f32x4 inv4; { const v4u mb = *(const v4u*)(wmaxc + src_n0 + 4 * (F.tid & 31));
        inv4.x = 127.0f / fmaxf(__builtin_bit_cast(float, mb.x), 1e-30f); inv4.y = 127.0f / fmaxf(__builtin_bit_cast(float, mb.y), 1e-30f); inv4.z = 127.0f / fmaxf(__builtin_bit_cast(float, mb.z), 1e-30f); inv4.w = 127.0f / fmaxf(__builtin_bit_cast(float, mb.w), 1e-30f); }
#pragma unroll
    for (int i = 0; i < 8; ++i) { const int q = F.tid + 512 * i, row = q >> 5, c4 = q & 31;
        const f32x4 v = *(const f32x4*)(W + (size_t)(k0 + row) * ldw + src_n0 + 4 * c4) * ks[k0 + row] * inv4;
        LAS float* t = T + row * 129 + 4 * c4; t[0] = v.x; t[1] = v.y; t[2] = v.z; t[3] = v.w; }
    __syncthreads();
#pragma unroll
    for (int i = 0; i < 2; ++i) { const int n = (F.tid >> 3) + 64 * i, kc = F.tid & 7;
        const LAS float* s = T + (16 * kc) * 129 + n; unsigned w[4];
#pragma unroll
        for (int j = 0; j < 4; ++j) w[j] = q8(s[(4 * j) * 129]) | (q8(s[(4 * j + 1) * 129]) << 8) | (q8(s[(4 * j + 2) * 129]) << 16) | (q8(s[(4 * j + 3) * 129]) << 24);
        v4u o; o.x = w[0]; o.y = w[1]; o.z = w[2]; o.w = w[3];
        *(v4u*)(WT + (size_t)(dst0 + 64 * (n >> 5) + (n & 31)) * K + k0 + 16 * kc) = o; }
    __syncthreads();
}
__device__ __forceinline__ void xq_row(const bf16* __restrict__ xrow, unsigned char* qrow, const float* __restrict__ ssq32, float* rowf, float s_w, int lane) {
    v4u v[4]; float m = 0.f;
#pragma unroll
    for (int j = 0; j < 4; ++j) { v[j] = *(const v4u*)(xrow + 8 * (lane + 64 * j)); const unsigned w[4] = {v[j].x, v[j].y, v[j].z, v[j].w};
#pragma unroll
        for (int i = 0; i < 4; ++i) m = fmaxf(m, fmaxf(fabsf(bflo(w[i])), fabsf(bfhi(w[i])))); }
    float ss = (lane < 32) ? ssq32[lane] : 0.f;
#pragma unroll
    for (int o = 1; o < 64; o <<= 1) { m = fmaxf(m, __shfl_xor(m, o)); ss += __shfl_xor(ss, o); }
    m = fmaxf(m, 1e-30f); const float inv = 127.0f / m;
    if (lane == 0) *rowf = (1.0f / sqrtf(ss * (1.f / DM) + EPS)) * (m * (1.0f / 127.0f)) * s_w;
#pragma unroll
    for (int j = 0; j < 4; ++j) { const unsigned w[4] = {v[j].x, v[j].y, v[j].z, v[j].w}; v2u o;
        o.x = q8(bflo(w[0]) * inv) | (q8(bfhi(w[0]) * inv) << 8) | (q8(bflo(w[1]) * inv) << 16) | (q8(bfhi(w[1]) * inv) << 24);
        o.y = q8(bflo(w[2]) * inv) | (q8(bfhi(w[2]) * inv) << 8) | (q8(bflo(w[3]) * inv) << 16) | (q8(bfhi(w[3]) * inv) << 24);
        *(v2u*)(qrow + 8 * (lane + 64 * j)) = o; }
}
__device__ __forceinline__ void q8_row(const bf16* __restrict__ xrow, unsigned char* qrow, float rs, float* rowf, int lane) {
    v4u v[4]; float m = 0.f;
#pragma unroll
    for (int j = 0; j < 4; ++j) { v[j] = *(const v4u*)(xrow + 8 * (lane + 64 * j)); const unsigned w[4] = {v[j].x, v[j].y, v[j].z, v[j].w};
#pragma unroll
        for (int i = 0; i < 4; ++i) m = fmaxf(m, fmaxf(fabsf(bflo(w[i])), fabsf(bfhi(w[i])))); }
#pragma unroll
    for (int o = 1; o < 64; o <<= 1) m = fmaxf(m, __shfl_xor(m, o));
    m = fmaxf(m, 1e-30f); const float inv = 127.0f / m;
    if (lane == 0) *rowf = rs * (m * (1.0f / 127.0f));
#pragma unroll
    for (int j = 0; j < 4; ++j) { const unsigned w[4] = {v[j].x, v[j].y, v[j].z, v[j].w}; v2u o;
        o.x = q8(bflo(w[0]) * inv) | (q8(bfhi(w[0]) * inv) << 8) | (q8(bflo(w[1]) * inv) << 16) | (q8(bfhi(w[1]) * inv) << 24);
        o.y = q8(bflo(w[2]) * inv) | (q8(bfhi(w[2]) * inv) << 8) | (q8(bflo(w[3]) * inv) << 16) | (q8(bfhi(w[3]) * inv) << 24);
        *(v2u*)(qrow + 8 * (lane + 64 * j)) = o; }
}
__device__ __forceinline__ void xb_row(const float* xrow, bf16* orow, float* rstd, unsigned char* qrow, float* rowfq, int lane) {
    const f32x4* xr = (const f32x4*)xrow + lane;
    f32x4 v[8]; float s = 0.f;
#pragma unroll
    for (int j = 0; j < 8; ++j) { v[j] = xr[64 * j]; s += (v[j].x * v[j].x + v[j].y * v[j].y) + (v[j].z * v[j].z + v[j].w * v[j].w); }
    const float r = 1.0f / sqrtf(wave_sum(s) * (1.f / DM) + EPS);
    if (lane == 0) *rstd = r;
    v2u* o8 = (v2u*)orow + lane; float mx = 0.f;
#pragma unroll
    for (int j = 0; j < 8; ++j) { v2u w; w.x = pk2(v[j].x, v[j].y); w.y = pk2(v[j].z, v[j].w); o8[64 * j] = w;
        v[j].x = bflo(w.x); v[j].y = bfhi(w.x); v[j].z = bflo(w.y); v[j].w = bfhi(w.y);
        mx = fmaxf(mx, fmaxf(fmaxf(fabsf(v[j].x), fabsf(v[j].y)), fmaxf(fabsf(v[j].z), fabsf(v[j].w)))); }
#pragma unroll
    for (int o = 1; o < 64; o <<= 1) mx = fmaxf(mx, __shfl_xor(mx, o));
    mx = fmaxf(mx, 1e-30f); const float inv = 127.0f / mx;
    if (lane == 0) *rowfq = r * (mx * (1.0f / 127.0f));
    unsigned* q4 = (unsigned*)qrow + lane;
#pragma unroll
    for (int j = 0; j < 8; ++j) q4[64 * j] = q8(v[j].x * inv) | (q8(v[j].y * inv) << 8) | (q8(v[j].z * inv) << 16) | (q8(v[j].w * inv) << 24);
}
__device__ __forceinline__ void rstd_from_partials(const float* __restrict__ ssqp, float* rstd, size_t gtid, size_t gthreads) {
    for (size_t r = gtid; r < (size_t)M; r += gthreads) { const f32x4* p = (const f32x4*)(ssqp + r * 32); f32x4 a = p[0];
#pragma unroll
        for (int i = 1; i < 8; ++i) a += p[i];
        rstd[r] = 1.0f / sqrtf(((a.x + a.y) + (a.z + a.w)) * (1.f / DM) + EPS); }
}
__device__ __forceinline__ void tile_norm_store(LAS float* tile, bf16* dst, int row0, int col_off, int wave, int lane) {
#pragma unroll
    for (int i = 0; i < 8; ++i) { const int t = wave * 8 + i;
        const f32x4 a = *(LAS f32x4*)(tile + t * 512 + 8 * lane), b = *(LAS f32x4*)(tile + t * 512 + 8 * lane + 4);
        const float s = (a.x * a.x + a.y * a.y) + (a.z * a.z + a.w * a.w) + (b.x * b.x + b.y * b.y) + (b.z * b.z + b.w * b.w);
        const float rstd = 1.0f / sqrtf(wave_sum(s) * (1.f / 512.f) + EPS);
        v4u o; o.x = pk2(a.x * rstd, a.y * rstd); o.y = pk2(a.z * rstd, a.w * rstd); o.z = pk2(b.x * rstd, b.y * rstd); o.w = pk2(b.z * rstd, b.w * rstd);
        *(v4u*)(dst + (size_t)(row0 + t) * DM + col_off + 8 * lane) = o; }
}
__device__ __forceinline__ void poolfold_item(Frame& F, const float* __restrict__ win, const float* __restrict__ pw, const float* __restrict__ ps, const float* __restrict__ g1, bf16* BtIn, int g, int kb) {
    LAS float* At = (LAS float*)F.lds; LAS float* Bt = (LAS float*)(F.lds + 32768);
    const int k0 = 64 * kb;
#pragma unroll
    for (int i = 0; i < 4; ++i) { const int q = F.tid + 512 * i, row = q >> 5, c4 = q & 31; *(LAS f32x4*)(At + row * 128 + 4 * c4) = *(const f32x4*)(win + (size_t)(k0 + row) * DIN + 128 * g + 4 * c4) * g1[k0 + row]; }
#pragma unroll
    for (int i = 0; i < 8; ++i) { const int q = F.tid + 512 * i, row = q >> 5, c4 = q & 31; *(LAS f32x4*)(Bt + row * 128 + 4 * c4) = *(const f32x4*)(pw + (size_t)(g * 128 + row) * 128 + 4 * c4); }
    __syncthreads();
    const int n = F.tid & 127, kg = F.tid >> 7;
    float acc[16];
#pragma unroll
    for (int i = 0; i < 16; ++i) acc[i] = 0.f;
    for (int j = 0; j < 128; j += 4) {
        const float b0 = Bt[(j + 0) * 128 + n], b1 = Bt[(j + 1) * 128 + n], b2 = Bt[(j + 2) * 128 + n], b3 = Bt[(j + 3) * 128 + n];
#pragma unroll
        for (int i = 0; i < 16; ++i) { const f32x4 a = *(LAS f32x4*)(At + (kg * 16 + i) * 128 + j); acc[i] += a.x * b0 + a.y * b1 + a.z * b2 + a.w * b3; }
    }
    const float sc = ps[128 * g + n];
    v4u o0, o1;
    o0.x = pk2(acc[0] * sc, acc[1] * sc); o0.y = pk2(acc[2] * sc, acc[3] * sc); o0.z = pk2(acc[4] * sc, acc[5] * sc); o0.w = pk2(acc[6] * sc, acc[7] * sc);
    o1.x = pk2(acc[8] * sc, acc[9] * sc); o1.y = pk2(acc[10] * sc, acc[11] * sc); o1.z = pk2(acc[12] * sc, acc[13] * sc); o1.w = pk2(acc[14] * sc, acc[15] * sc);
    bf16* dst = BtIn + (size_t)(128 * g + n) * DM + k0 + kg * 16;
    *(v4u*)dst = o0; *(v4u*)(dst + 8) = o1;
    __syncthreads();
}
__device__ __forceinline__ void filter_item(Frame& F, const float* __restrict__ w1, const float* __restrict__ b1, const float* __restrict__ fr, const float* __restrict__ w2, const float* __restrict__ b2,
                                            const float* __restrict__ w3, const float* __restrict__ b3, const float* __restrict__ hbias, bf16* RF, int fi) {
    LAS float* ZF = (LAS float*)F.lds; LAS float* H1 = ZF + 512; LAS float* H2 = ZF + 1536; LAS float* W1s = ZF + 2560; LAS float* W2s = ZF + 3712;
    const int t0 = 16 * fi;
    for (int q = F.tid; q < 272; q += 512) *(LAS f32x4*)(W1s + 4 * q) = *(const f32x4*)(w1 + 4 * q);
#pragma unroll
    for (int i = 0; i < 2; ++i) { const int q = F.tid + 512 * i; *(LAS f32x4*)(W2s + 4 * q) = *(const f32x4*)(w2 + 4 * q); }
    if (F.tid < 272) { const int tt = F.tid / 17, f = F.tid % 17; const float t = (float)(t0 + tt);
        float v;
        if (f == 0) v = t / 2047.0f;
        else { const int j = (f - 1) & 7; const float band = 1e-4f + (float)j * ((7.0f - 1e-4f) / 7.0f); const float w = (6.283185307179586f * t) / 2048.0f; const float a = band * w; v = (f <= 8) ? __cosf(a) : -__sinf(a); }
        ZF[tt * 17 + f] = v; }
    __syncthreads();
#pragma unroll
    for (int rep = 0; rep < 2; ++rep) { const int p = F.tid + 512 * rep, tt = p >> 6, j = p & 63; float s = b1[j];
#pragma unroll
        for (int i = 0; i < 17; ++i) s += ZF[tt * 17 + i] * W1s[i * 64 + j];
        H1[tt * 64 + j] = __sinf(fr[j] * s); }
    __syncthreads();
#pragma unroll
    for (int rep = 0; rep < 2; ++rep) { const int p = F.tid + 512 * rep, tt = p >> 6, j = p & 63; float s = b2[j];
#pragma unroll 16
        for (int i = 0; i < 64; ++i) s += H1[tt * 64 + i] * W2s[i * 64 + j];
        H2[tt * 64 + j] = __sinf(fr[j] * s); }
    __syncthreads();
    const int c = F.tid;
    const float delta = -3.0701134573253944f + (float)c * ((-15.350567286626972f + 3.0701134573253944f) / 511.0f);
    const float ad = fabsf(delta);
    bf16* rf = RF + (size_t)c * hy::RFS;
#pragma unroll 1
    for (int dir = 0; dir < 2; ++dir) { const int o = dir * 512 + c; const float bo = b3[o];
        float wc[64];
#pragma unroll
        for (int i = 0; i < 64; ++i) wc[i] = w3[i * 1024 + o];
#pragma unroll 1
        for (int tt = 0; tt < 16; ++tt) { float s = bo;
#pragma unroll
            for (int i = 0; i < 64; i += 4) { const f32x4 hv = *(LAS f32x4*)(H2 + tt * 64 + i); s += (hv.x * wc[i] + hv.y * wc[i + 1]) + (hv.z * wc[i + 2] + hv.w * wc[i + 3]); }
            const int t = t0 + tt; const float tl = (float)t / 2047.0f; float val = s * __expf(-tl * ad);
            if (dir == 0) { if (t == 0) val += hbias[c]; rf[2048 - t] = (bf16)f2bf(val); }
            else if (t >= 1) rf[2048 + t] = (bf16)f2bf(val); } }
    if (fi == 0) { rf[0] = 0;
#pragma unroll
        for (int i = 4096; i < hy::RFS; ++i) rf[i] = 0; }
    __syncthreads();
}
__device__ __forceinline__ void unpack4(const v2u w, float (&x)[4]) { x[0] = bflo(w.x); x[1] = bfhi(w.x); x[2] = bflo(w.y); x[3] = bfhi(w.y); }
__device__ __forceinline__ void pair_norm_store(Frame& F, const float (&y)[8][4], bf16* dst, size_t row0, int col_off, int cq) {
    LAS float* part = (LAS float*)F.lds;
    float ss[8];
#pragma unroll
    for (int k = 0; k < 8; ++k) ss[k] = wave_sum((y[k][0] * y[k][0] + y[k][1] * y[k][1]) + (y[k][2] * y[k][2] + y[k][3] * y[k][3]));
    if (F.lane == 0) { *(LAS f32x4*)(part + F.wave * 8) = (f32x4){ss[0], ss[1], ss[2], ss[3]}; *(LAS f32x4*)(part + F.wave * 8 + 4) = (f32x4){ss[4], ss[5], ss[6], ss[7]}; }
    __syncthreads();
    const f32x4 pa = *(LAS f32x4*)(part + (F.wave ^ 1) * 8), pb = *(LAS f32x4*)(part + (F.wave ^ 1) * 8 + 4);
    const float po[8] = {pa.x, pa.y, pa.z, pa.w, pb.x, pb.y, pb.z, pb.w};
#pragma unroll
    for (int k = 0; k < 8; ++k) { const float rstd = 1.0f / sqrtf((ss[k] + po[k]) * (1.f / 512.f) + EPS);
        v2u o; o.x = pk2(y[k][0] * rstd, y[k][1] * rstd); o.y = pk2(y[k][2] * rstd, y[k][3] * rstd);
        *(v2u*)(dst + (row0 + k) * DM + col_off + 4 * cq) = o; }
    __syncthreads();
}
__device__ __forceinline__ void hyprep_item(Frame& F, const bf16* __restrict__ PROJ, const float* __restrict__ cw, const float* __restrict__ cb, bf16* ZT, bf16* X0, int b, int tile) {
    const int tb = F.tid >> 7, cq = F.tid & 127, c0 = 4 * cq, tw = tile * 32 + tb * 8; const size_t rb = (size_t)b * SEQ;
    float z[8][4];
    v2u rh[3][10];
#pragma unroll
    for (int j = 0; j < 3; ++j)
#pragma unroll
        for (int o = 0; o < 10; ++o) { const int t = tw - 1 + o; const int tc = ((t >= 0) && (t < SEQ)) ? t : tw; rh[j][o] = *(const v2u*)(PROJ + (rb + tc) * DINP + O_HY + 512 * j + c0); }
#pragma unroll
    for (int jj = 0; jj < 3; ++jj) { const int j = (jj == 0) ? 1 : (jj == 1) ? 2 : 0; const int cc = 512 * j + c0;
        const f32x4 w0 = *(const f32x4*)(cw + cc), w1 = *(const f32x4*)(cw + 1536 + cc), w2 = *(const f32x4*)(cw + 3072 + cc), bs = *(const f32x4*)(cb + cc);
        float x[10][4];
#pragma unroll
        for (int o = 0; o < 10; ++o) { const int t = tw - 1 + o; const bool ok = (t >= 0) && (t < SEQ); unpack4(rh[j][o], x[o]);
            if (!ok) { x[o][0] = 0.f; x[o][1] = 0.f; x[o][2] = 0.f; x[o][3] = 0.f; } }
        if (jj == 0) {
#pragma unroll
            for (int k = 0; k < 8; ++k)
#pragma unroll
                for (int i = 0; i < 4; ++i) z[k][i] = w0[i] * x[k][i] + w1[i] * x[k + 1][i] + w2[i] * x[k + 2][i] + bs[i];
        } else if (jj == 1) {
#pragma unroll
            for (int k = 0; k < 8; ++k)
#pragma unroll
                for (int i = 0; i < 4; ++i) z[k][i] *= w0[i] * x[k][i] + w1[i] * x[k + 1][i] + w2[i] * x[k + 2][i] + bs[i];
#pragma unroll
            for (int i = 0; i < 4; ++i) { v4u o; o.x = pk2(z[0][i], z[1][i]); o.y = pk2(z[2][i], z[3][i]); o.z = pk2(z[4][i], z[5][i]); o.w = pk2(z[6][i], z[7][i]);
                *(v4u*)(ZT + ((size_t)(c0 + i) * NSEQ + b) * SEQ + tw) = o; }
        } else {
#pragma unroll
            for (int k = 0; k < 8; ++k) { float u0[4];
#pragma unroll
                for (int i = 0; i < 4; ++i) u0[i] = w0[i] * x[k][i] + w1[i] * x[k + 1][i] + w2[i] * x[k + 2][i] + bs[i];
                v2u o; o.x = pk2(u0[0], u0[1]); o.y = pk2(u0[2], u0[3]); *(v2u*)(X0 + (rb + tw + k) * HYC + c0) = o; }
        }
    }
}
__device__ __forceinline__ void pool_item(Frame& F, const bf16* __restrict__ PROJ, bf16* MIXED, int b, int tile) {
    const int tb = F.tid >> 7, cq = F.tid & 127, c0 = 4 * cq, g = cq >> 5, half = 1 << g, tw = tile * 32 + tb * 8; const size_t rb = (size_t)b * SEQ;
    float x[23][4];
#pragma unroll
    for (int o = 0; o < 23; ++o) { const int t = tw - 8 + o; const bool ok = (t >= 0) && (t < SEQ); const int tc = ok ? t : tw;
        const v2u w = *(const v2u*)(PROJ + (rb + tc) * DINP + c0); unpack4(w, x[o]);
        if (!ok) { x[o][0] = 0.f; x[o][1] = 0.f; x[o][2] = 0.f; x[o][3] = 0.f; } }
    float y[8][4];
#pragma unroll
    for (int k = 0; k < 8; ++k) { const int oc = 8 + k, t = tw + k; const int lo = (t - half > 0) ? t - half : 0, hi = (t + half < SEQ) ? t + half : SEQ; const float inv = 1.0f / (float)(hi - lo);
#pragma unroll
        for (int i = 0; i < 4; ++i) {
            const float w1 = x[oc - 1][i] + x[oc][i];
            const float w2 = w1 + (x[oc - 2][i] + x[oc + 1][i]);
            const float w4 = w2 + ((x[oc - 4][i] + x[oc - 3][i]) + (x[oc + 2][i] + x[oc + 3][i]));
            const float w8 = w4 + (((x[oc - 8][i] + x[oc - 7][i]) + (x[oc - 6][i] + x[oc - 5][i])) + ((x[oc + 4][i] + x[oc + 5][i]) + (x[oc + 6][i] + x[oc + 7][i])));
            const float S = (g == 0) ? w1 : (g == 1) ? w2 : (g == 2) ? w4 : w8;
            y[k][i] = S * inv - x[oc][i]; } }
    pair_norm_store(F, y, MIXED, rb + tw, 0, cq);
}
__device__ __forceinline__ void hyfin_item(Frame& F, const bf16* __restrict__ YC, const bf16* __restrict__ X0, bf16* MIXED, int b, int tile) {
    const int tb = F.tid >> 7, cq = F.tid & 127, c0 = 4 * cq, tw = tile * 32 + tb * 8; const size_t rb = (size_t)b * SEQ;
    float yc[4][8], y[8][4];
#pragma unroll
    for (int i = 0; i < 4; ++i) { const v4u v = *(const v4u*)(YC + ((size_t)(c0 + i) * NSEQ + b) * SEQ + tw);
        yc[i][0] = bflo(v.x); yc[i][1] = bfhi(v.x); yc[i][2] = bflo(v.y); yc[i][3] = bfhi(v.y); yc[i][4] = bflo(v.z); yc[i][5] = bfhi(v.z); yc[i][6] = bflo(v.w); yc[i][7] = bfhi(v.w); }
#pragma unroll
    for (int k = 0; k < 8; ++k) { float xv[4]; unpack4(*(const v2u*)(X0 + (rb + tw + k) * HYC + c0), xv);
#pragma unroll
        for (int i = 0; i < 4; ++i) y[k][i] = yc[i][k] * xv[i]; }
    pair_norm_store(F, y, MIXED, rb + tw, 1536, cq);
}
struct PrepGains { float q[3][8], k[3][8]; };
__device__ __forceinline__ void load8(const float* p, float (&o)[8]) { const f32x4 a = *(const f32x4*)p, b = *(const f32x4*)(p + 4); o[0] = a.x; o[1] = a.y; o[2] = a.z; o[3] = a.w; o[4] = b.x; o[5] = b.y; o[6] = b.z; o[7] = b.w; }
__device__ __forceinline__ void unpack8(const v4u w, float (&x)[8]) { x[0] = bflo(w.x); x[1] = bfhi(w.x); x[2] = bflo(w.y); x[3] = bfhi(w.y); x[4] = bflo(w.z); x[5] = bfhi(w.z); x[6] = bflo(w.w); x[7] = bfhi(w.w); }
__device__ __forceinline__ v4u pack8(const float (&x)[8]) { v4u o; o.x = pk2(x[0], x[1]); o.y = pk2(x[2], x[3]); o.z = pk2(x[4], x[5]); o.w = pk2(x[6], x[7]); return o; }
__device__ __forceinline__ float ssq8(const float (&x)[8]) { return ((x[0] * x[0] + x[1] * x[1]) + (x[2] * x[2] + x[3] * x[3])) + ((x[4] * x[4] + x[5] * x[5]) + (x[6] * x[6] + x[7] * x[7])); }
__device__ __forceinline__ float sum8lanes(float v) { v += __shfl_xor(v, 1); v += __shfl_xor(v, 2); v += __shfl_xor(v, 4); return v; }
__device__ __forceinline__ void prep_row(const bf16* __restrict__ PROJ, bf16* Q, bf16* KV, const PrepGains& G, const float* __restrict__ ROPE, int m, int lane) {
    const int h = lane >> 3, sub = lane & 7;
    const bf16* pr = PROJ + (size_t)m * DINP; bf16* qr = Q + (size_t)m * NQ + 192 * h + 8 * sub; bf16* kr = KV + (size_t)m * NKVP + KVHS * h + 8 * sub;
    const v4u pev = *(const v4u*)(pr + O_KPE + 8 * sub);
    const v4u k0 = *(const v4u*)(kr), k1 = *(const v4u*)(kr + 64);
    float cs[8], sn[8]; { const float* rp = ROPE + (size_t)(m & (SEQ - 1)) * 64 + 8 * (sub & 3); load8(rp, cs); load8(rp + 32, sn); }
    const float sg = (sub < 4) ? -1.f : 1.f;
    { float a0[8], a1[8], pe[8]; unpack8(k0, a0); unpack8(k1, a1); unpack8(pev, pe);
      const float ss = sum8lanes((ssq8(a0) + ssq8(a1)) + ssq8(pe));
      const float sk = 1.0f / sqrtf(ss * (1.f / 192.f) + EPS);
      float r[8], o[8];
#pragma unroll
      for (int i = 0; i < 8; ++i) { a0[i] *= sk * G.k[0][i]; a1[i] *= sk * G.k[1][i]; r[i] = pe[i] * sk * G.k[2][i]; }
#pragma unroll
      for (int i = 0; i < 8; ++i) { const float rp = __shfl_xor(r[i], 4); o[i] = r[i] * cs[i] + sg * rp * sn[i]; }
      *(v4u*)(kr) = pack8(a0); *(v4u*)(kr + 64) = pack8(a1); *(v4u*)(kr + 128) = pack8(o); }
}
__device__ __forceinline__ void attn_norm_row(bf16* MIXED, int m, int lane) {
    v4u* p = (v4u*)(MIXED + (size_t)m * DM + 512 + 16 * lane); v4u a = p[0], b = p[1];
    unsigned w[8] = {a.x, a.y, a.z, a.w, b.x, b.y, b.z, b.w}; float s = 0.f;
#pragma unroll
    for (int i = 0; i < 8; ++i) { const float x = bflo(w[i]), y = bfhi(w[i]); s += x * x + y * y; }
    const float rstd = 1.0f / sqrtf(wave_sum(s) * (1.f / 1024.f) + EPS);
#pragma unroll
    for (int i = 0; i < 8; ++i) w[i] = pk2(bflo(w[i]) * rstd, bfhi(w[i]) * rstd);
    a.x = w[0]; a.y = w[1]; a.z = w[2]; a.w = w[3]; b.x = w[4]; b.y = w[5]; b.z = w[6]; b.w = w[7]; p[0] = a; p[1] = b;
}

#define DEFPTRS() unsigned char* ws = args.ws + (size_t)(unsigned)opq_s(0); \
    bf16* BtIn = (bf16*)(ws + WS_BTIN); bf16* BtUq = (bf16*)(ws + WS_BTUQ); bf16* BtKv = (bf16*)(ws + WS_BTKV); bf16* BtOut = (bf16*)(ws + WS_BTOUT); bf16* BtUp = (bf16*)(ws + WS_BTUP); bf16* BtDn = (bf16*)(ws + WS_BTDN); \
    bf16* RF = (bf16*)(ws + WS_RF); bf16* Hb = (bf16*)(ws + WS_H); bf16* PROJ = (bf16*)(ws + WS_PROJ); bf16* Qb = (bf16*)(ws + WS_Q); bf16* KVb = (bf16*)(ws + WS_KV); \
    bf16* ZT = (bf16*)(ws + WS_ZT); bf16* X0 = (bf16*)(ws + WS_X0); bf16* YC = (bf16*)(ws + WS_YC); float* EDGE = (float*)(ws + WS_EDGE); float* ROPE = (float*)(ws + WS_ROPE); float* SSQP = (float*)(ws + WS_SSQP); float* RSTD = (float*)(ws + WS_RSTD); bf16* XB2 = (bf16*)(ws + WS_XB2); unsigned char* XQ = (unsigned char*)(ws + WS_XQ); float* SSQCQ = (float*)(ws + WS_SSQCQ); unsigned char* BtInQ = (unsigned char*)(ws + WS_BTINQ); float* CSIN = (float*)(ws + WS_CSIN); float* RSTDQ = (float*)(ws + WS_RSTDQ); float* SSQKPE = (float*)(ws + WS_SSQKPE); unsigned char* BtUpQ = (unsigned char*)(ws + WS_BTUP); bf16* ACT = (bf16*)(ws + WS_ACT); \
    bf16* XA = (bf16*)args.out; \
    (void)BtIn; (void)BtUq; (void)BtKv; (void)BtOut; (void)BtUp; (void)BtDn; (void)RF; (void)Hb; (void)PROJ; (void)Qb; (void)KVb; (void)ZT; (void)X0; (void)YC; (void)EDGE; (void)ROPE; (void)SSQP; (void)RSTD; (void)XB2; (void)XQ; (void)SSQCQ; (void)BtInQ; (void)CSIN; (void)RSTDQ; (void)SSQKPE; (void)BtUpQ; (void)ACT; (void)XA
__global__ void __launch_bounds__(NWAVES * 64, 2) fwd(Args args) {
    extern __shared__ __attribute__((aligned(16))) unsigned char lds_raw[];
    Frame F;
    F.lds = (LAS unsigned char*)lds_raw;
    F.tid = threadIdx.x; F.lane = F.tid & 63; F.wave = __builtin_amdgcn_readfirstlane(F.tid >> 6);
    F.G = gridDim.x; { const int bx = blockIdx.x; F.vcu = (F.G % 8 == 0) ? (bx % 8) * (F.G / 8) + bx / 8 : bx; F.bx = bx; } F.G0 = F.G; F.vcu0 = F.vcu; F.bx0 = F.bx;
    volatile LAS unsigned* MISC = (volatile LAS unsigned*)(F.lds + MISC_OFF);
    if (F.tid < 64) MISC[F.tid] = 0u;
    __syncthreads();
    unsigned* ctl = (unsigned*)(args.ws + WS_CTL);
    const int lo = args.ph_lo, hi = args.ph_hi;
    XcdBarrier bar; bar.bar = ctl + CW_BAR; bar.x = 0; bar.st = MISC + 8;
    if (hi - lo > 1) bar = xcd_barrier_post(ctl + CW_BAR, MISC + 8);
    float* out = args.out;

#pragma unroll 1
    for (int layer = 0; layer < DEPTH; ++layer) {
        const int pb = layer * NPH;
        if (pb + NPH <= lo || pb >= hi) continue;
#define IN(k) (lo <= pb + (k) && pb + (k) < hi)
#define ENTER() DEFPTRS(); F.G = opq_s(F.G0); F.vcu = opq_s(F.vcu0); F.bx = opq_s(F.bx0); F.tid = opq(threadIdx.x); F.lane = F.tid & 63; F.wave = __builtin_amdgcn_readfirstlane(F.tid >> 6); const int gw = F.vcu * NWAVES + F.wave, NGW = F.G * NWAVES, wg = F.vcu; const size_t gtid = (size_t)wg * 512 + F.tid, gthreads = (size_t)F.G * 512; (void)gw; (void)NGW; (void)wg; (void)gtid; (void)gthreads
#define SEAM(k) do { if (pb + (k) + 1 < hi) xcd_barrier(bar); } while (0)

        if (IN(0)) { ENTER();
            const float* win = args.in[I_WIN] + (size_t)layer * DM * DIN; const float* g1 = args.in[I_ANG] + layer * DM;
            for (int it = wg; it < 256; it += F.G) {
                if (it < 128) poolfold_item(F, win, args.in[I_PW] + (size_t)layer * 4 * 128 * 128, args.in[I_PS] + (size_t)layer * 512, g1, BtIn, it >> 5, it & 31);
                else filter_item(F, args.in[I_FW1] + (size_t)layer * 17 * 64, args.in[I_FB1] + layer * 64, args.in[I_FFR] + layer * 64, args.in[I_FW2] + (size_t)layer * 64 * 64, args.in[I_FB2] + layer * 64,
                                 args.in[I_FW3] + (size_t)layer * 64 * 1024, args.in[I_FB3] + layer * 1024, args.in[I_HBIAS] + layer * 512, RF, it - 128);
            }
            constexpr int T_IN = 19 * 16, T_UQ = 12 * 4, T_KV = 16 * 2, T_OUT = 16 * 16, T_UP = 88 * 16, T_DN = 16 * 44, T_ALL = T_IN + T_UQ + T_KV + T_OUT + T_UP + T_DN;
            for (int it = wg; it < T_ALL; it += F.G) {
                int r = it; CvtTile d;
                if (r < T_IN) { const int nt = r >> 4, kt = r & 15, n0 = 512 + 128 * nt; d = CvtTile{win, g1, BtIn, DIN, DM, n0, 128 * kt, DIN, {n0, n0 + 32, n0 + 64, n0 + 96}}; }
                else if ((r -= T_IN) < T_UQ) { const int nt = r >> 2, kt = r & 3, n0 = 128 * nt; d = CvtTile{args.in[I_WUQ] + (size_t)layer * 512 * NQ, args.in[I_QNG] + layer * 512, BtUq, NQ, 512, n0, 128 * kt, NQ, {n0, n0 + 32, n0 + 64, n0 + 96}}; }
                else if ((r -= T_UQ) < T_KV) { const int nt = r >> 1, kt = r & 1, n0 = 128 * nt;
                    d = CvtTile{args.in[I_WUKV] + (size_t)layer * 256 * 2048, args.in[I_KVNG] + layer * 256, BtKv, 2048, 256, n0, 128 * kt, 2048, {n0, n0 + 32, n0 + 64, n0 + 96}}; }
                else if ((r -= T_KV) < T_OUT) { const int nt = r >> 4, kt = r & 15, n0 = 128 * nt; d = CvtTile{args.in[I_WOUT] + (size_t)layer * DM * DM, args.in[I_GNG] + layer * DM, BtOut, DM, DM, n0, 128 * kt, DM, {n0, n0 + 32, n0 + 64, n0 + 96}}; }
                else if ((r -= T_OUT) < T_UP) { const int nt = r >> 4, kt = r & 15;
                    absmax_tile(F, args.in[I_WUP] + (size_t)layer * DM * NUP, args.in[I_FNG] + layer * DM, NUP, 128 * nt, 128 * kt, ctl + CW_WMAXC + layer * NUP); continue; }
                else { r -= T_UP; const int nt = r / 44, kt = r % 44, n0 = 128 * nt; d = CvtTile{args.in[I_WDN] + (size_t)layer * DFF * DM, nullptr, BtDn, DM, DFF, n0, 128 * kt, DM, {n0, n0 + 32, n0 + 64, n0 + 96}}; }
                cvt_tile(F, d);
            }
            { unsigned zz = 0u; asm volatile("" : "+v"(zz)); v4u z = {zz, zz, zz, zz};
              for (size_t i = gtid; i < (size_t)(DINP - DIN) * DM / 8; i += gthreads) *(v4u*)(BtIn + (size_t)DIN * DM + i * 8) = z;
}
            if (layer == 0) for (size_t i = gtid; i < (size_t)SEQ * 32; i += gthreads) { const int pos = (int)(i >> 5), ri = (int)(i & 31);
                const float freq = exp2f(-(float)ri * (13.287712379549449f / 32.0f)); float sn, cs; sincosf((float)pos * freq, &sn, &cs); ROPE[pos * 64 + ri] = cs; ROPE[pos * 64 + 32 + ri] = sn; }
            if (layer == 0) { for (int m = gw; m < M; m += NGW) xb_row(m < MP ? args.in[I_XP] + (size_t)m * DM : args.in[I_XS] + (size_t)(m - MP) * DM, XA + (size_t)m * DM, RSTD + m, XQ + (size_t)m * DM, RSTDQ + m, F.lane); }
            else rstd_from_partials(SSQP, RSTD, gtid, gthreads);
            xcd_barrier(bar);
            for (int r = gw; r < NINQ; r += NGW) q8_row(BtIn + (size_t)(r < 512 ? r : r + 1024) * DM, BtInQ + (size_t)r * DM, 1.0f, CSIN + r, F.lane);
            if (layer > 0) for (int m = gw; m < M; m += NGW) q8_row(XA + (size_t)m * DM, XQ + (size_t)m * DM, RSTD[m], RSTDQ + m, F.lane);
            SEAM(0);
        }
        if (IN(1)) { ENTER();
            { pg8::Gemm g{(const bf16*)XQ, (const bf16*)BtInQ, M, NINQ, DM / 2, DM / 2}; pg8::StaticOrder S; S.init(M, NINQ, F.G, F.bx);
              pg8::EpiBf16 E{PROJ, DINP, RSTDQ, 0, -1, nullptr, 0.f, nullptr, 0, CSIN, 2, 4, nullptr, -1, nullptr, 0, nullptr, nullptr, nullptr, 0};
              pg8::gemm_phase<pg8::EpiBf16, pg8::StaticOrder, true>(F.lds, g, S, E); }
            { pg8::Gemm g{XA, BtIn + (size_t)512 * DM, M, 1024, DM, DM}; pg8::StaticOrder S; S.init(M, 1024, F.G, F.bx);
              pg8::EpiBf16 E{PROJ + 512, DINP, RSTD, 0, O_CKV / 256 - 2, (LAS float*)(F.lds + HALO_OFF), EPS, SSQCQ, O_CQ / 256 - 2, nullptr, 1 << 30, 0, SSQKPE, O_KPE / 256 - 2, nullptr, 0, nullptr, nullptr, nullptr, 0};
              pg8::gemm_phase<pg8::EpiBf16, pg8::StaticOrder>(F.lds, g, S, E); }
            SEAM(1);
        }
        if (IN(2)) { ENTER();
            { pg8::Gemm g{PROJ + O_CQ, BtUq, M, NQ, 512, DINP}; pg8::StaticOrder S; S.init(M, NQ, F.G, F.bx); pg8::EpiBf16 E{Qb, NQ, nullptr, 0, -1, nullptr, 0.f, nullptr, 0, nullptr, 1 << 30, 0, nullptr, -1, nullptr, 0, nullptr, nullptr, nullptr, 0};
              pg8::gemm_phase<pg8::EpiBf16, pg8::StaticOrder>(F.lds, g, S, E); }
            { pg8::Gemm g{PROJ + O_CKV, BtKv, M, 2048, 256, DINP}; pg8::StaticOrder S; S.init(M, 2048, F.G, F.bx); pg8::EpiBf16 E{KVb, NKVP, nullptr, 1, -1, (LAS float*)(F.lds + HALO_OFF), EPS, nullptr, 0, nullptr, 1 << 30, 0, nullptr, -1, PROJ + O_KPE, DINP, ROPE, args.in[I_KHG] + layer * 192, SSQKPE, SEQ - 1};
              pg8::gemm_phase<pg8::EpiBf16, pg8::StaticOrder>(F.lds, g, S, E); }
            const float* hcw = args.in[I_HCW] + (size_t)layer * 3 * 1536; const float* hcb = args.in[I_HCB] + layer * 1536;
            for (int it = wg; it < NSEQ * 64; it += F.G) hyprep_item(F, PROJ, hcw, hcb, ZT, X0, it >> 6, it & 63);
            SEAM(2);
        }
        if (IN(3)) { ENTER();
            const int odd = __builtin_amdgcn_readfirstlane(opq((F.bx >> 3) & 1));
            if (!odd) { for (int u = wg; u < 2 * HYC; u += F.G) hy::conv_unit(F.lds, ZT, RF, YC, u >> 1, u & 1); __syncthreads(); F.tid = opq(threadIdx.x); }
            for (int it = wg; it < NSEQ * 64; it += F.G) pool_item(F, PROJ, Hb, it >> 6, it & 63);
            if (odd) { __syncthreads(); for (int u = wg; u < 2 * HYC; u += F.G) hy::conv_unit(F.lds, ZT, RF, YC, u >> 1, u & 1); }
            SEAM(3);
        }
        if (IN(4)) { ENTER();
            float gqm, gkm; { const float* qhg = args.in[I_QHG] + layer * 192; const float* khg = args.in[I_KHG] + layer * 192;
                gqm = fmaxf(fmaxf(fabsf(qhg[F.lane]), fabsf(qhg[64 + F.lane])), fabsf(qhg[128 + F.lane])); gkm = fmaxf(fmaxf(fabsf(khg[F.lane]), fabsf(khg[64 + F.lane])), fabsf(khg[128 + F.lane]));
#pragma unroll
                for (int o = 1; o < 64; o <<= 1) { gqm = fmaxf(gqm, __shfl_xor(gqm, o)); gkm = fmaxf(gkm, __shfl_xor(gkm, o)); } }
            const float Mnat = 13.856406460551018f * gqm * gkm;
            const bool sm_fast = __builtin_amdgcn_readfirstlane((Mnat <= 40.0f) ? 1 : 0) != 0;
            const float negMC = __builtin_bit_cast(float, __builtin_amdgcn_readfirstlane(__builtin_bit_cast(int, -Mnat * 1.4426950408889634f)));
            for (int i = 0; i * F.G < NSEQ * NH * 8; ++i) {
                int p, qb; const int c = F.bx;
                if (F.G == 256) { p = i * 32 + (c & 7) * 4 + (c >> 6); qb = (c >> 3) & 7; } else { const int Lq = i * F.G + c; p = Lq >> 3; qb = Lq & 7; }
                if (p < NSEQ * NH) { const int b = p >> 3, h = p & 7;
                    const bf16* qp = Qb + (size_t)(b * SEQ + qb * 256) * NQ + h * 192; const bf16* kp = KVb + (size_t)(b * SEQ) * NKVP + h * KVHS; bf16* op = Hb + (size_t)(b * SEQ + qb * 256) * DM + 512 + h * 128;
                    const float* sq = SSQCQ + (size_t)(b * SEQ + qb * 256) * 8; const float* qgp = args.in[I_QHG] + layer * 192; const float* rp0 = ROPE + (size_t)(qb * 256) * 64;
                    if (sm_fast) at::attn_unit<true>(negMC, qp, kp, kp + 192, op, SEQ, (char*)lds_raw, sq, qgp, rp0);
                    else at::attn_unit<false>(0.f, qp, kp, kp + 192, op, SEQ, (char*)lds_raw, sq, qgp, rp0); }
            }
            for (int it = wg; it < NSEQ * 64; it += F.G) hyfin_item(F, YC, X0, Hb, it >> 6, it & 63);
            SEAM(4);
        }
        if (IN(5)) { ENTER();
            for (int m = gw; m < M; m += NGW) attn_norm_row(Hb, m, F.lane);
            SEAM(5);
        }
        if (IN(6)) { ENTER();
            pg8::Gemm g{Hb, BtOut, M, DM, DM, DM}; pg8::StaticOrder S; S.init(M, DM, F.G, F.bx);
            pg8::EpiResid16 E{XA, XB2, out, DM, SSQP, 0};
            pg8::gemm_phase<pg8::EpiResid16, pg8::StaticOrder>(F.lds, g, S, E);
            SEAM(6);
        }
        if (IN(7)) { ENTER();
            const unsigned* wmaxc = ctl + CW_WMAXC + layer * NUP;
            const int p7odd = __builtin_amdgcn_readfirstlane(opq((F.bx >> 3) & 1));
            if (p7odd) { for (int m = gw; m < M; m += NGW) xq_row(XB2 + (size_t)m * DM, XQ + (size_t)m * DM, SSQP + (size_t)m * 32, RSTD + m, 1.0f, F.lane); __syncthreads(); }
            for (int it = wg; it < 88 * 16; it += F.G) { const int nt = it >> 4, kt = it & 15; const int nv = (nt < 44) ? nt : nt - 44;
                cvtq_tile(F, args.in[I_WUP] + (size_t)layer * DM * NUP, args.in[I_FNG] + layer * DM, NUP, DM, BtUpQ, 128 * nt, 128 * kt, 256 * nv + ((nt < 44) ? 0 : 32), wmaxc); }
            if (!p7odd) { for (int m = gw; m < M; m += NGW) xq_row(XB2 + (size_t)m * DM, XQ + (size_t)m * DM, SSQP + (size_t)m * 32, RSTD + m, 1.0f, F.lane); }
            SEAM(7);
        }
        if (IN(8)) { ENTER();
            pg8::Gemm g{(const bf16*)XQ, (const bf16*)BtUpQ, M, NUP, DM / 2, DM / 2}; pg8::StaticOrder S; S.init(M, NUP, F.G, F.bx);
            pg8::EpiGate E{ACT, DFF, EDGE, args.in[I_FCW] + (size_t)layer * 3 * DFF, args.in[I_FCB] + layer * DFF, DFF, (LAS float*)(F.lds + HALO_OFF), RSTD, ctl + CW_WMAXC + layer * NUP};
            pg8::gemm_phase<pg8::EpiGate, pg8::StaticOrder, true>(F.lds, g, S, E);
            SEAM(8);
        }
        if (IN(9)) { ENTER();
            const float* fcw = args.in[I_FCW] + (size_t)layer * 3 * DFF;
            for (unsigned i = (unsigned)gtid; i < (unsigned)((M / 256) * 2 * (DFF / 4)); i += (unsigned)gthreads) {
                const unsigned ri = i / (unsigned)(DFF / 4), c4 = (i % (unsigned)(DFF / 4)) * 4u, pm = ri >> 1, e = ri & 1u;
                const float* eb = EDGE + (ri * 3u) * (unsigned)DFF + c4;
                f32x4 pre = *(const f32x4*)(eb + DFF); const f32x4 v = *(const f32x4*)(eb + 2 * DFF);
                if (e == 0u && (pm & 7u) != 0u) { const f32x4 gp = *(const f32x4*)(EDGE + (((pm - 1u) * 2u + 1u) * 3u) * (unsigned)DFF + c4); pre += *(const f32x4*)(fcw + c4) * gp; }
                if (e == 1u && (pm & 7u) != 7u) { const f32x4 gn = *(const f32x4*)(EDGE + (((pm + 1u) * 2u + 0u) * 3u) * (unsigned)DFF + c4); pre += *(const f32x4*)(fcw + 2 * DFF + c4) * gn; }
                v2u o; o.x = pk2(pg8::silu_f(pre.x) * v.x, pg8::silu_f(pre.y) * v.y); o.y = pk2(pg8::silu_f(pre.z) * v.z, pg8::silu_f(pre.w) * v.w);
                *(v2u*)(ACT + (pm * 256u + (e ? 255u : 0u)) * (unsigned)DFF + c4) = o;
            }
            SEAM(9);
        }
        if (IN(10)) { ENTER();
            pg8::Gemm g{ACT, BtDn, M, DM, DFF, DFF}; pg8::StaticOrder S; S.init(M, DM, F.G, F.bx);
            pg8::EpiResid16 E{XB2, XA, out, DM, SSQP, (layer + 1 < DEPTH) ? 0 : 1};
            pg8::gemm_phase<pg8::EpiResid16, pg8::StaticOrder>(F.lds, g, S, E);
            SEAM(10);
        }
#undef IN
#undef ENTER
#undef SEAM
    }
}

extern "C" void kernel_launch(void* const* d_in, const int* in_sizes, int n_in, void* d_out, int out_size, void* d_ws, size_t ws_size, hipStream_t stream) {
    static int grid = 0;
    if (grid == 0) {
        if (n_in != N_IN || out_size != M * DM || ws_size < WS_END) { fprintf(stderr, "kernel_launch: unexpected shapes (n_in %d, out %d, ws %zu, need %zu)\n", n_in, out_size, ws_size, (size_t)WS_END); grid = -1; return; }
        int dev = 0, cus = 0;
        if (hipGetDevice(&dev) != hipSuccess || hipDeviceGetAttribute(&cus, hipDeviceAttributeMultiprocessorCount, dev) != hipSuccess) { grid = -1; return; }
        if (hipFuncSetAttribute((const void*)fwd, hipFuncAttributeMaxDynamicSharedMemorySize, LDS_BYTES) != hipSuccess) { fprintf(stderr, "kernel_launch: hipFuncSetAttribute failed\n"); grid = -1; return; }
        int per_cu = 0;
        if (hipOccupancyMaxActiveBlocksPerMultiprocessor(&per_cu, (const void*)fwd, NWAVES * 64, LDS_BYTES) != hipSuccess || per_cu < 1) fprintf(stderr, "kernel_launch: occupancy query reports %d\n", per_cu);
        (void)hipGetLastError();
        grid = cus;
    }
    if (grid < 0) return;
    (void)hipMemsetAsync((char*)d_ws + WS_CTL, 0, CTL_BYTES, stream);
    Args a{};
    for (int i = 0; i < N_IN; ++i) a.in[i] = (const float*)d_in[i];
    a.out = (float*)d_out; a.ws = (unsigned char*)d_ws;
#if MK_ONE_LAUNCH
    a.ph_lo = 0; a.ph_hi = DEPTH * NPH;
    hipLaunchKernelGGL(fwd, dim3(grid), dim3(NWAVES * 64), LDS_BYTES, stream, a);
#else
    for (int p = 0; p < DEPTH * NPH; ++p) { a.ph_lo = p; a.ph_hi = p + 1; hipLaunchKernelGGL(fwd, dim3(grid), dim3(NWAVES * 64), LDS_BYTES, stream, a); }
#endif
    const hipError_t le = hipPeekAtLastError();
    if (le != hipSuccess) fprintf(stderr, "kernel_launch: launch failed: %s\n", hipGetErrorName(le));
}
```

Before: 16.42 ms.

## Move k_pe RoPE/norm out of KV epilogue into row prep and rebalance phases

```diff
diff --git a/kernel.hip b/kernel.hip
--- a/kernel.hip
+++ b/kernel.hip
@@ -52,8 +52,6 @@
     int norm_pn; PG8_LAS float* red; float eps;
     float* ssq_out; int ssq_pn0;
     const float* cscale; int pn_skip_from, pn_skip;
-    float* ssq_kpe_out; int kpe_pn;
-    const bf16_t* kpe_src; int kpe_ld; const float* rope; const float* kgain; const float* ssq_kpe_in; int pos_mask;
     __device__ __forceinline__ void operator()(f32x4 (&acc)[2][2][4][2], const Unit& u, int wr, int wc, int fr, int fq) const {
         const int pno = (u.pn >= pn_skip_from) ? u.pn + pn_skip : u.pn;
         bf16_t* Ot = O + (size_t)(u.pm * BM) * ldc + (kvscatter ? u.pn * 320 : pno * BM);
@@ -84,66 +82,7 @@
                     asm volatile("" ::: "memory"); }
             return;
         }
-        if (kpe_src != nullptr) {
-            const int frl = opq(fr);
-            if (wc < 2) {
-#pragma unroll
-                for (int ai = 0; ai < 2; ++ai)
-#pragma unroll
-                    for (int m = 0; m < 4; ++m) { float s = 0.f;
-#pragma unroll
-                        for (int bj = 0; bj < 2; ++bj) { const f32x4 a = acc[ai][bj][m][0], b = acc[ai][bj][m][1];
-                            s += ((a[0] * a[0] + a[1] * a[1]) + (a[2] * a[2] + a[3] * a[3])) + ((b[0] * b[0] + b[1] * b[1]) + (b[2] * b[2] + b[3] * b[3])); }
-                        s += __shfl_xor(s, 16); s += __shfl_xor(s, 32); if (fq == 0) red[(ai * HALF + wr * 64 + m * 16 + frl) * 2 + wc] = s; }
-            }
-            asm volatile("s_waitcnt lgkmcnt(0)" ::: "memory"); __builtin_amdgcn_s_barrier(); asm volatile("" ::: "memory");
-            typedef float f32x2 __attribute__((ext_vector_type(2)));
-            if (wc < 2) {
-#pragma unroll
-                for (int ai = 0; ai < 2; ++ai)
-#pragma unroll
-                    for (int m = 0; m < 4; ++m) { const int rl = ai * HALF + wr * 64 + m * 16 + frl; const f32x2 p = *(const PG8_LAS f32x2*)(red + rl * 2);
-                        const float sk = 1.0f / __builtin_sqrtf(((p[0] + p[1]) + ssq_kpe_in[u.pm * BM + rl]) * (1.0f / 192.0f) + eps);
-                        u32x4 w[2];
-#pragma unroll
-                        for (int bj = 0; bj < 2; ++bj) { const float* kgp = kgain + wc * 64 + bj * 32 + 8 * fq;
-                            const f32x4 v0 = acc[ai][bj][m][0] * sk * *(const f32x4*)kgp, v1 = acc[ai][bj][m][1] * sk * *(const f32x4*)(kgp + 4);
-                            w[bj].x = cvt_pk_bf16(v0[0], v0[1]); w[bj].y = cvt_pk_bf16(v0[2], v0[3]); w[bj].z = cvt_pk_bf16(v1[0], v1[1]); w[bj].w = cvt_pk_bf16(v1[2], v1[3]); }
-                        store_lines(Ot + (size_t)((ai * HALF + m * 16) * ldc), L, w[0], w[1]);
-                        asm volatile("" ::: "memory"); }
-            } else {
-#pragma unroll
-                for (int ai = 0; ai < 2; ++ai)
-#pragma unroll
-                    for (int m = 0; m < 4; ++m) { u32x4 w[2];
-#pragma unroll
-                        for (int bj = 0; bj < 2; ++bj) { const f32x4 v0 = acc[ai][bj][m][0], v1 = acc[ai][bj][m][1];
-                            w[bj].x = cvt_pk_bf16(v0[0], v0[1]); w[bj].y = cvt_pk_bf16(v0[2], v0[3]); w[bj].z = cvt_pk_bf16(v1[0], v1[1]); w[bj].w = cvt_pk_bf16(v1[2], v1[3]); }
-                        store_lines(Ot + (size_t)((ai * HALF + m * 16) * ldc), L, w[0], w[1]);
-                        asm volatile("" ::: "memory"); }
-                __builtin_amdgcn_sched_barrier(0);
-                const int ai2 = wc - 2;
-                const f32x4 ga0 = *(const f32x4*)(kgain + 128 + 8 * fq), ga1 = *(const f32x4*)(kgain + 132 + 8 * fq), gb0 = *(const f32x4*)(kgain + 160 + 8 * fq), gb1 = *(const f32x4*)(kgain + 164 + 8 * fq);
-                const float ga[8] = {ga0[0], ga0[1], ga0[2], ga0[3], ga1[0], ga1[1], ga1[2], ga1[3]}, gb[8] = {gb0[0], gb0[1], gb0[2], gb0[3], gb1[0], gb1[1], gb1[2], gb1[3]};
-#pragma unroll 1
-                for (int m = 0; m < 4; ++m) { const int rl = ai2 * HALF + wr * 64 + m * 16 + frl, grow = u.pm * BM + rl; const f32x2 p = *(const PG8_LAS f32x2*)(red + rl * 2);
-                    const float sk = 1.0f / __builtin_sqrtf(((p[0] + p[1]) + ssq_kpe_in[grow]) * (1.0f / 192.0f) + eps);
-                    const u32x4 ra = *(const u32x4*)(kpe_src + (size_t)grow * kpe_ld + 8 * fq), rb = *(const u32x4*)(kpe_src + (size_t)grow * kpe_ld + 32 + 8 * fq);
-                    const float* rp = rope + (size_t)(grow & pos_mask) * 64 + 8 * fq;
-                    const f32x4 c0 = *(const f32x4*)rp, c1 = *(const f32x4*)(rp + 4), s0 = *(const f32x4*)(rp + 32), s1 = *(const f32x4*)(rp + 36);
-                    const float cs[8] = {c0[0], c0[1], c0[2], c0[3], c1[0], c1[1], c1[2], c1[3]}, sn[8] = {s0[0], s0[1], s0[2], s0[3], s1[0], s1[1], s1[2], s1[3]};
-                    const unsigned wa[4] = {ra.x, ra.y, ra.z, ra.w}, wb[4] = {rb.x, rb.y, rb.z, rb.w}; float oa[8], ob[8];
-#pragma unroll
-                    for (int i = 0; i < 8; ++i) { const unsigned ua = wa[i >> 1], ub = wb[i >> 1];
-                        const float xa = __builtin_bit_cast(float, (i & 1) ? (ua & 0xffff0000u) : (ua << 16)) * sk * ga[i], xb = __builtin_bit_cast(float, (i & 1) ? (ub & 0xffff0000u) : (ub << 16)) * sk * gb[i];
-                        oa[i] = xa * cs[i] - xb * sn[i]; ob[i] = xb * cs[i] + xa * sn[i]; }
-                    u32x4 qa, qb; qa.x = cvt_pk_bf16(oa[0], oa[1]); qa.y = cvt_pk_bf16(oa[2], oa[3]); qa.z = cvt_pk_bf16(oa[4], oa[5]); qa.w = cvt_pk_bf16(oa[6], oa[7]);
-                    qb.x = cvt_pk_bf16(ob[0], ob[1]); qb.y = cvt_pk_bf16(ob[2], ob[3]); qb.z = cvt_pk_bf16(ob[4], ob[5]); qb.w = cvt_pk_bf16(ob[6], ob[7]);
-                    bf16_t* kp = O + (size_t)grow * ldc + u.pn * 320 + 128 + 8 * fq; *(u32x4*)kp = qa; *(u32x4*)(kp + 32) = qb; }
-            }
-            return;
-        }
-        const bool want_ssq = (ssq_out != nullptr && (unsigned)(u.pn - ssq_pn0) < 2u) || (ssq_kpe_out != nullptr && u.pn == kpe_pn);
+        const bool want_ssq = ssq_out != nullptr && (unsigned)(u.pn - ssq_pn0) < 2u;
         f32x4 csc[2][2];
         if (cscale) {
 #pragma unroll
@@ -162,8 +101,7 @@
                     s += ((v0[0] * v0[0] + v0[1] * v0[1]) + (v0[2] * v0[2] + v0[3] * v0[3])) + ((v1[0] * v1[0] + v1[1] * v1[1]) + (v1[2] * v1[2] + v1[3] * v1[3]));
                     w[bj].x = cvt_pk_bf16(v0[0], v0[1]); w[bj].y = cvt_pk_bf16(v0[2], v0[3]); w[bj].z = cvt_pk_bf16(v1[0], v1[1]); w[bj].w = cvt_pk_bf16(v1[2], v1[3]); }
                 store_lines(Ot + (size_t)((ai * HALF + m * 16) * ldc), L, w[0], w[1]);
-                if (want_ssq) { s += __shfl_xor(s, 16); s += __shfl_xor(s, 32);
-                    if (fq == 0) { if (ssq_kpe_out != nullptr && u.pn == kpe_pn) { if (wc == 0) ssq_kpe_out[row0 + ai * HALF + m * 16] = s; } else ssq_out[(size_t)(row0 + ai * HALF + m * 16) * 8 + (u.pn - ssq_pn0) * 4 + wc] = s; } }
+                if (want_ssq) { s += __shfl_xor(s, 16); s += __shfl_xor(s, 32); if (fq == 0) ssq_out[(size_t)(row0 + ai * HALF + m * 16) * 8 + (u.pn - ssq_pn0) * 4 + wc] = s; }
                 asm volatile("" ::: "memory"); }
     }
 };
@@ -670,8 +608,7 @@
 constexpr size_t WS_BTINQ = WS_SSQCQ + SZ_SSQCQ, SZ_BTINQ = (size_t)NINQ * DM;
 constexpr size_t WS_CSIN = WS_BTINQ + SZ_BTINQ, SZ_CSIN = (size_t)NINQ * 4;
 constexpr size_t WS_RSTDQ = WS_CSIN + SZ_CSIN, SZ_RSTDQ = (size_t)M * 4;
-constexpr size_t WS_SSQKPE = WS_RSTDQ + SZ_RSTDQ, SZ_SSQKPE = (size_t)M * 4;
-constexpr size_t WS_END = WS_SSQKPE + SZ_SSQKPE;
+constexpr size_t WS_END = WS_RSTDQ + SZ_RSTDQ;
 constexpr size_t WS_ACT = WS_PROJ;
 static_assert((size_t)M * DFF * 2 <= SZ_PROJ + SZ_Q + SZ_KV, "ACT overlay");
 constexpr size_t WS_XB2 = WS_ACT + (size_t)M * DFF * 2;
@@ -740,7 +677,7 @@
     asm volatile("s_waitcnt vmcnt(0)" ::: "memory");
     __syncthreads();
     if (threadIdx.x == 0) {
-        unsigned* bar = b.bar + opq_s(0);
+        unsigned* bar = b.bar;
         __builtin_amdgcn_s_waitcnt(0);
         unsigned nloc = b.st[0], nx = b.st[1];
         if (nloc == 0u) { xcd_barrier_complete(bar, b.x, nloc, nx); b.st[0] = nloc; b.st[1] = nx; }
@@ -1096,9 +1033,9 @@
 #define DEFPTRS() unsigned char* ws = args.ws + (size_t)(unsigned)opq_s(0); \
     bf16* BtIn = (bf16*)(ws + WS_BTIN); bf16* BtUq = (bf16*)(ws + WS_BTUQ); bf16* BtKv = (bf16*)(ws + WS_BTKV); bf16* BtOut = (bf16*)(ws + WS_BTOUT); bf16* BtUp = (bf16*)(ws + WS_BTUP); bf16* BtDn = (bf16*)(ws + WS_BTDN); \
     bf16* RF = (bf16*)(ws + WS_RF); bf16* Hb = (bf16*)(ws + WS_H); bf16* PROJ = (bf16*)(ws + WS_PROJ); bf16* Qb = (bf16*)(ws + WS_Q); bf16* KVb = (bf16*)(ws + WS_KV); \
-    bf16* ZT = (bf16*)(ws + WS_ZT); bf16* X0 = (bf16*)(ws + WS_X0); bf16* YC = (bf16*)(ws + WS_YC); float* EDGE = (float*)(ws + WS_EDGE); float* ROPE = (float*)(ws + WS_ROPE); float* SSQP = (float*)(ws + WS_SSQP); float* RSTD = (float*)(ws + WS_RSTD); bf16* XB2 = (bf16*)(ws + WS_XB2); unsigned char* XQ = (unsigned char*)(ws + WS_XQ); float* SSQCQ = (float*)(ws + WS_SSQCQ); unsigned char* BtInQ = (unsigned char*)(ws + WS_BTINQ); float* CSIN = (float*)(ws + WS_CSIN); float* RSTDQ = (float*)(ws + WS_RSTDQ); float* SSQKPE = (float*)(ws + WS_SSQKPE); unsigned char* BtUpQ = (unsigned char*)(ws + WS_BTUP); bf16* ACT = (bf16*)(ws + WS_ACT); \
+    bf16* ZT = (bf16*)(ws + WS_ZT); bf16* X0 = (bf16*)(ws + WS_X0); bf16* YC = (bf16*)(ws + WS_YC); float* EDGE = (float*)(ws + WS_EDGE); float* ROPE = (float*)(ws + WS_ROPE); float* SSQP = (float*)(ws + WS_SSQP); float* RSTD = (float*)(ws + WS_RSTD); bf16* XB2 = (bf16*)(ws + WS_XB2); unsigned char* XQ = (unsigned char*)(ws + WS_XQ); float* SSQCQ = (float*)(ws + WS_SSQCQ); unsigned char* BtInQ = (unsigned char*)(ws + WS_BTINQ); float* CSIN = (float*)(ws + WS_CSIN); float* RSTDQ = (float*)(ws + WS_RSTDQ); unsigned char* BtUpQ = (unsigned char*)(ws + WS_BTUP); bf16* ACT = (bf16*)(ws + WS_ACT); \
     bf16* XA = (bf16*)args.out; \
-    (void)BtIn; (void)BtUq; (void)BtKv; (void)BtOut; (void)BtUp; (void)BtDn; (void)RF; (void)Hb; (void)PROJ; (void)Qb; (void)KVb; (void)ZT; (void)X0; (void)YC; (void)EDGE; (void)ROPE; (void)SSQP; (void)RSTD; (void)XB2; (void)XQ; (void)SSQCQ; (void)BtInQ; (void)CSIN; (void)RSTDQ; (void)SSQKPE; (void)BtUpQ; (void)ACT; (void)XA
+    (void)BtIn; (void)BtUq; (void)BtKv; (void)BtOut; (void)BtUp; (void)BtDn; (void)RF; (void)Hb; (void)PROJ; (void)Qb; (void)KVb; (void)ZT; (void)X0; (void)YC; (void)EDGE; (void)ROPE; (void)SSQP; (void)RSTD; (void)XB2; (void)XQ; (void)SSQCQ; (void)BtInQ; (void)CSIN; (void)RSTDQ; (void)BtUpQ; (void)ACT; (void)XA
 __global__ void __launch_bounds__(NWAVES * 64, 2) fwd(Args args) {
     extern __shared__ __attribute__((aligned(16))) unsigned char lds_raw[];
     Frame F;
@@ -1119,8 +1056,9 @@
         const int pb = layer * NPH;
         if (pb + NPH <= lo || pb >= hi) continue;
 #define IN(k) (lo <= pb + (k) && pb + (k) < hi)
-#define ENTER() DEFPTRS(); F.G = opq_s(F.G0); F.vcu = opq_s(F.vcu0); F.bx = opq_s(F.bx0); F.tid = opq(threadIdx.x); F.lane = F.tid & 63; F.wave = __builtin_amdgcn_readfirstlane(F.tid >> 6); const int gw = F.vcu * NWAVES + F.wave, NGW = F.G * NWAVES, wg = F.vcu; const size_t gtid = (size_t)wg * 512 + F.tid, gthreads = (size_t)F.G * 512; (void)gw; (void)NGW; (void)wg; (void)gtid; (void)gthreads
+#define ENTER() DEFPTRS(); F.G = opq_s(F.G0); F.vcu = opq_s(F.vcu0); F.bx = opq_s(F.bx0); F.tid = opq(threadIdx.x); F.lane = F.tid & 63; F.wave = __builtin_amdgcn_readfirstlane(F.tid >> 6); const int gw = F.vcu * NWAVES + F.wave, NGW = F.G * NWAVES, wg = F.vcu; const size_t gtid = (size_t)wg * 512 + F.tid, gthreads = (size_t)F.G * 512; (void)gw; (void)NGW; (void)wg; (void)gtid; (void)gthreads; const bool row_xl = (F.G % 8 == 0) && ((M / 8) % F.G == 0); const int row_step = row_xl ? F.G : NGW, row_iters = row_xl ? (M / 8) / F.G : (M + NGW - 1 - gw) / NGW, row_first = row_xl ? (F.bx & 7) * (M / 8) + (F.bx >> 3) * NWAVES + F.wave : gw; (void)row_step; (void)row_iters; (void)row_first
 #define SEAM(k) do { if (pb + (k) + 1 < hi) xcd_barrier(bar); } while (0)
+#define ROW_LOOP(mvar) for (int rk_ = 0, mvar = row_first; rk_ < row_iters; ++rk_, mvar += row_step)
 
         if (IN(0)) { ENTER();
             const float* win = args.in[I_WIN] + (size_t)layer * DM * DIN; const float* g1 = args.in[I_ANG] + layer * DM;
@@ -1147,35 +1085,42 @@
 }
             if (layer == 0) for (size_t i = gtid; i < (size_t)SEQ * 32; i += gthreads) { const int pos = (int)(i >> 5), ri = (int)(i & 31);
                 const float freq = exp2f(-(float)ri * (13.287712379549449f / 32.0f)); float sn, cs; sincosf((float)pos * freq, &sn, &cs); ROPE[pos * 64 + ri] = cs; ROPE[pos * 64 + 32 + ri] = sn; }
-            if (layer == 0) { for (int m = gw; m < M; m += NGW) xb_row(m < MP ? args.in[I_XP] + (size_t)m * DM : args.in[I_XS] + (size_t)(m - MP) * DM, XA + (size_t)m * DM, RSTD + m, XQ + (size_t)m * DM, RSTDQ + m, F.lane); }
+            if (layer == 0) { ROW_LOOP(m) xb_row(m < MP ? args.in[I_XP] + (size_t)m * DM : args.in[I_XS] + (size_t)(m - MP) * DM, XA + (size_t)m * DM, RSTD + m, XQ + (size_t)m * DM, RSTDQ + m, F.lane); }
             else rstd_from_partials(SSQP, RSTD, gtid, gthreads);
             xcd_barrier(bar);
             for (int r = gw; r < NINQ; r += NGW) q8_row(BtIn + (size_t)(r < 512 ? r : r + 1024) * DM, BtInQ + (size_t)r * DM, 1.0f, CSIN + r, F.lane);
-            if (layer > 0) for (int m = gw; m < M; m += NGW) q8_row(XA + (size_t)m * DM, XQ + (size_t)m * DM, RSTD[m], RSTDQ + m, F.lane);
+            if (layer > 0) ROW_LOOP(m) q8_row(XA + (size_t)m * DM, XQ + (size_t)m * DM, RSTD[m], RSTDQ + m, F.lane);
             SEAM(0);
         }
         if (IN(1)) { ENTER();
             { pg8::Gemm g{(const bf16*)XQ, (const bf16*)BtInQ, M, NINQ, DM / 2, DM / 2}; pg8::StaticOrder S; S.init(M, NINQ, F.G, F.bx);
-              pg8::EpiBf16 E{PROJ, DINP, RSTDQ, 0, -1, nullptr, 0.f, nullptr, 0, CSIN, 2, 4, nullptr, -1, nullptr, 0, nullptr, nullptr, nullptr, 0};
+              pg8::EpiBf16 E{PROJ, DINP, RSTDQ, 0, -1, nullptr, 0.f, nullptr, 0, CSIN, 2, 4};
               pg8::gemm_phase<pg8::EpiBf16, pg8::StaticOrder, true>(F.lds, g, S, E); }
             { pg8::Gemm g{XA, BtIn + (size_t)512 * DM, M, 1024, DM, DM}; pg8::StaticOrder S; S.init(M, 1024, F.G, F.bx);
-              pg8::EpiBf16 E{PROJ + 512, DINP, RSTD, 0, O_CKV / 256 - 2, (LAS float*)(F.lds + HALO_OFF), EPS, SSQCQ, O_CQ / 256 - 2, nullptr, 1 << 30, 0, SSQKPE, O_KPE / 256 - 2, nullptr, 0, nullptr, nullptr, nullptr, 0};
+              pg8::EpiBf16 E{PROJ + 512, DINP, RSTD, 0, O_CKV / 256 - 2, (LAS float*)(F.lds + HALO_OFF), EPS, SSQCQ, O_CQ / 256 - 2, nullptr, 1 << 30, 0};
               pg8::gemm_phase<pg8::EpiBf16, pg8::StaticOrder>(F.lds, g, S, E); }
             SEAM(1);
         }
         if (IN(2)) { ENTER();
-            { pg8::Gemm g{PROJ + O_CQ, BtUq, M, NQ, 512, DINP}; pg8::StaticOrder S; S.init(M, NQ, F.G, F.bx); pg8::EpiBf16 E{Qb, NQ, nullptr, 0, -1, nullptr, 0.f, nullptr, 0, nullptr, 1 << 30, 0, nullptr, -1, nullptr, 0, nullptr, nullptr, nullptr, 0};
+            { pg8::Gemm g{PROJ + O_CQ, BtUq, M, NQ, 512, DINP}; pg8::StaticOrder S; S.init(M, NQ, F.G, F.bx); pg8::EpiBf16 E{Qb, NQ, nullptr, 0, -1, nullptr, 0.f, nullptr, 0, nullptr, 1 << 30, 0};
               pg8::gemm_phase<pg8::EpiBf16, pg8::StaticOrder>(F.lds, g, S, E); }
-            { pg8::Gemm g{PROJ + O_CKV, BtKv, M, 2048, 256, DINP}; pg8::StaticOrder S; S.init(M, 2048, F.G, F.bx); pg8::EpiBf16 E{KVb, NKVP, nullptr, 1, -1, (LAS float*)(F.lds + HALO_OFF), EPS, nullptr, 0, nullptr, 1 << 30, 0, nullptr, -1, PROJ + O_KPE, DINP, ROPE, args.in[I_KHG] + layer * 192, SSQKPE, SEQ - 1};
+            { pg8::Gemm g{PROJ + O_CKV, BtKv, M, 2048, 256, DINP}; pg8::StaticOrder S; S.init(M, 2048, F.G, F.bx); pg8::EpiBf16 E{KVb, NKVP, nullptr, 1, -1, nullptr, 0.f, nullptr, 0, nullptr, 1 << 30, 0};
               pg8::gemm_phase<pg8::EpiBf16, pg8::StaticOrder>(F.lds, g, S, E); }
             const float* hcw = args.in[I_HCW] + (size_t)layer * 3 * 1536; const float* hcb = args.in[I_HCB] + layer * 1536;
-            for (int it = wg; it < NSEQ * 64; it += F.G) hyprep_item(F, PROJ, hcw, hcb, ZT, X0, it >> 6, it & 63);
+            for (int it = wg; it < 2 * NSEQ * 64; it += F.G) {
+                if (it < NSEQ * 64) hyprep_item(F, PROJ, hcw, hcb, ZT, X0, it >> 6, it & 63);
+                else pool_item(F, PROJ, Hb, (it - NSEQ * 64) >> 6, it & 63);
+            }
             SEAM(2);
         }
         if (IN(3)) { ENTER();
             const int odd = __builtin_amdgcn_readfirstlane(opq((F.bx >> 3) & 1));
-            if (!odd) { for (int u = wg; u < 2 * HYC; u += F.G) hy::conv_unit(F.lds, ZT, RF, YC, u >> 1, u & 1); __syncthreads(); F.tid = opq(threadIdx.x); }
-            for (int it = wg; it < NSEQ * 64; it += F.G) pool_item(F, PROJ, Hb, it >> 6, it & 63);
+            const float* qhg = args.in[I_QHG] + layer * 192; const float* khg = args.in[I_KHG] + layer * 192;
+            if (!odd) { for (int u = wg; u < 2 * HYC; u += F.G) hy::conv_unit(F.lds, ZT, RF, YC, u >> 1, u & 1); }
+            { PrepGains PG; { const int sub = F.lane & 7;
+#pragma unroll
+                for (int i = 0; i < 3; ++i) { load8(qhg + 64 * i + 8 * sub, PG.q[i]); load8(khg + 64 * i + 8 * sub, PG.k[i]); } }
+              for (int m = gw; m < M; m += NGW) prep_row(PROJ, Qb, KVb, PG, ROPE, m, F.lane); }
             if (odd) { __syncthreads(); for (int u = wg; u < 2 * HYC; u += F.G) hy::conv_unit(F.lds, ZT, RF, YC, u >> 1, u & 1); }
             SEAM(3);
         }
@@ -1200,7 +1145,7 @@
             SEAM(4);
         }
         if (IN(5)) { ENTER();
-            for (int m = gw; m < M; m += NGW) attn_norm_row(Hb, m, F.lane);
+            ROW_LOOP(m) attn_norm_row(Hb, m, F.lane);
             SEAM(5);
         }
         if (IN(6)) { ENTER();
@@ -1212,10 +1157,10 @@
         if (IN(7)) { ENTER();
             const unsigned* wmaxc = ctl + CW_WMAXC + layer * NUP;
             const int p7odd = __builtin_amdgcn_readfirstlane(opq((F.bx >> 3) & 1));
-            if (p7odd) { for (int m = gw; m < M; m += NGW) xq_row(XB2 + (size_t)m * DM, XQ + (size_t)m * DM, SSQP + (size_t)m * 32, RSTD + m, 1.0f, F.lane); __syncthreads(); }
+            if (p7odd) { ROW_LOOP(m) xq_row(XB2 + (size_t)m * DM, XQ + (size_t)m * DM, SSQP + (size_t)m * 32, RSTD + m, 1.0f, F.lane); __syncthreads(); }
             for (int it = wg; it < 88 * 16; it += F.G) { const int nt = it >> 4, kt = it & 15; const int nv = (nt < 44) ? nt : nt - 44;
                 cvtq_tile(F, args.in[I_WUP] + (size_t)layer * DM * NUP, args.in[I_FNG] + layer * DM, NUP, DM, BtUpQ, 128 * nt, 128 * kt, 256 * nv + ((nt < 44) ? 0 : 32), wmaxc); }
-            if (!p7odd) { for (int m = gw; m < M; m += NGW) xq_row(XB2 + (size_t)m * DM, XQ + (size_t)m * DM, SSQP + (size_t)m * 32, RSTD + m, 1.0f, F.lane); }
+            if (!p7odd) { ROW_LOOP(m) xq_row(XB2 + (size_t)m * DM, XQ + (size_t)m * DM, SSQP + (size_t)m * 32, RSTD + m, 1.0f, F.lane); }
             SEAM(7);
         }
         if (IN(8)) { ENTER();
@@ -1246,6 +1191,7 @@
 #undef IN
 #undef ENTER
 #undef SEAM
+#undef ROW_LOOP
     }
 }
 
```

Result: no change. 16.40 ms (-0.1%).
